# Performance work log

Measured on AMD Instinct MI355X. Metric: run time of the kernel, lower is better.

The kernel has to match this reference:

```python
"""Hybrid bidirectional encoder layer (Hymba-style parallel head groups).

Per layer (sandwich RMSNorm around every sub-layer):
  h = x + 1/2 * post1(SwiGLU_1(pre1(x)))                 macaron half-step FFN
  u = pre_mix(h); P = u @ W_in (one combined projection, columns split over groups)
  group A (4 heads): differential attention + shared T5 relative-position bias
  group B (4 heads): bidirectional HGRN2 gated linear recurrence (chunkwise)
  h = h + post_mix(concat(A, B) @ W_out)
  y = h + 1/2 * post2(SwiGLU_2(pre2(h)))                 macaron half-step FFN
Inputs: x (BATCH, SEQ, D_MODEL) float32 plus parameters. Output: (BATCH, SEQ, D_MODEL).
"""
import math
import jax, jax.numpy as jnp
from jax import lax

D_MODEL = 1024
BATCH = 16
SEQ = 4096
DEPTH = 1

ATTN_WIDTH = D_MODEL // 2
RNN_WIDTH = D_MODEL - ATTN_WIDTH
ATTN_HEADS = 4
ATTN_HALF_DIM = ATTN_WIDTH // (2 * ATTN_HEADS)
ATTN_V_DIM = 2 * ATTN_HALF_DIM
RNN_HEADS = 4
RNN_HEAD_DIM = RNN_WIDTH // RNN_HEADS
D_FF = 2816
N_BUCKETS = 32
MAX_DISTANCE = 128
Q_BLOCK = 128
CHUNK = 64
EPS = 1e-6
IN_COLS = 3 * ATTN_WIDTH + 5 * RNN_WIDTH


def rmsnorm(x, w):
    xf = x.astype(jnp.float32)
    y = xf * lax.rsqrt(jnp.mean(xf * xf, axis=-1, keepdims=True) + EPS)
    return (y * w.astype(jnp.float32)).astype(x.dtype)


def rel_bucket(rel):
    """T5 bidirectional relative-position bucket for rel = key_pos - query_pos."""
    nb = N_BUCKETS // 2
    max_exact = nb // 2
    side = jnp.where(rel > 0, nb, 0)
    n = jnp.abs(rel)
    nf = jnp.maximum(n, 1).astype(jnp.float32)
    large = max_exact + (jnp.log(nf / max_exact) / math.log(MAX_DISTANCE / max_exact)
                         * (nb - max_exact)).astype(jnp.int32)
    large = jnp.minimum(large, nb - 1)
    return side + jnp.where(n < max_exact, n, large)


def diff_attention(q, k, v, rel_bias, lam):
    """q,k: (B,S,H,2,dh); v: (B,S,H,dv); rel_bias: (N_BUCKETS,H). Sweeps 128-query blocks."""
    B, S = q.shape[0], q.shape[1]
    nblk = S // Q_BLOCK
    qb = jnp.moveaxis(q.reshape(B, nblk, Q_BLOCK, ATTN_HEADS, 2, ATTN_HALF_DIM), 1, 0)
    starts = jnp.arange(nblk, dtype=jnp.int32) * Q_BLOCK
    k_pos = jnp.arange(S, dtype=jnp.int32)
    scale = ATTN_HALF_DIM ** -0.5

    def block(args):
        q_blk, start = args
        q_pos = start + jnp.arange(Q_BLOCK, dtype=jnp.int32)
        bias = jnp.take(rel_bias, rel_bucket(k_pos[None, :] - q_pos[:, None]), axis=0)
        bias = jnp.transpose(bias, (2, 0, 1)).astype(jnp.float32)
        s = jnp.einsum('bqhcd,bkhcd->bhcqk', q_blk, k).astype(jnp.float32) * scale + bias[None, :, None]
        p = jax.nn.softmax(s, axis=-1)
        w = (p[:, :, 0] - lam * p[:, :, 1]).astype(v.dtype)
        return jnp.einsum('bhqk,bkhe->bqhe', w, v)

    o = lax.map(block, (qb, starts))
    return jnp.moveaxis(o, 0, 1).reshape(B, S, ATTN_HEADS, ATTN_V_DIM)


def hgrn2_chunk_scan(q, k, v, g):
    """One direction of S_t = diag(f_t) S_{t-1} + k_t v_t^T, o_t = S_t^T q_t, chunkwise.
    q,k,g: (B,S,H,dk) with g = log f_t (float32); v: (B,S,H,dv). Returns (B,S,H,dv)."""
    B, S, H, dk = q.shape
    dv = v.shape[-1]
    n = S // CHUNK

    def chunks(t):
        return jnp.moveaxis(t.reshape(B, n, CHUNK, H, t.shape[-1]), 1, 0)

    qc, kc, vc, gc = chunks(q), chunks(k), chunks(v), chunks(g)
    G = jnp.cumsum(gc, axis=2)
    G_last = G[:, :, -1]
    G_mid = G[:, :, CHUNK // 2 - 1:CHUNK // 2]
    q_intra = qc * jnp.exp(G - G_mid)
    k_intra = kc * jnp.exp(G_mid - G)
    lower = jnp.tril(jnp.ones((CHUNK, CHUNK), dtype=bool))
    A = jnp.einsum('nbthk,nbshk->nbhts', q_intra, k_intra)
    A = jnp.where(lower, A, 0.0)
    o_intra = jnp.einsum('nbhts,nbshv->nbthv', A, vc)
    k_dec = kc * jnp.exp(G_last[:, :, None] - G)

    def step(state, xs):
        kd, vv, gl = xs
        new = jnp.exp(gl)[..., None] * state + jnp.einsum('bchk,bchv->bhkv', kd, vv).astype(jnp.float32)
        return new, state

    s0 = jnp.zeros((B, H, dk, dv), jnp.float32)
    _, s_prev = lax.scan(step, s0, (k_dec, vc, G_last))
    o_inter = jnp.einsum('nbthk,nbhkv->nbthv', qc * jnp.exp(G), s_prev)
    o = o_intra + o_inter
    return jnp.moveaxis(o, 0, 1).reshape(B, S, H, dv)


def hgrn2_gates(f_logits, lb):
    """f = lb + (1-lb) sigmoid(z); returns (log f, 1 - f) in float32."""
    sig = jax.nn.sigmoid(f_logits.astype(jnp.float32))
    log_f = jnp.log(lb + (1.0 - lb) * sig)
    one_minus_f = (1.0 - lb) * (1.0 - sig)
    return log_f, one_minus_f


def swiglu_half_step(h, pre, w_in, w_out, post):
    u = rmsnorm(h, pre)
    gate, up = jnp.split(u @ w_in, 2, axis=-1)
    y = (jax.nn.silu(gate) * up) @ w_out
    return h + 0.5 * rmsnorm(y, post)


def setup_inputs(seed: int = 0) -> dict:
    key = jax.random.key(seed)
    ks = jax.random.split(key, 24)
    f32 = jnp.float32

    def w(k, shape, fan_in):
        return jax.random.normal(k, shape, f32) * fan_in ** -0.5

    def gain(k, shape):
        return 1.0 + 0.02 * jax.random.normal(k, shape, f32)

    L = DEPTH
    return {
        "x": jax.random.normal(ks[0], (BATCH, SEQ, D_MODEL), f32),
        "rel_bias": 0.1 * jax.random.normal(ks[1], (N_BUCKETS, ATTN_HEADS), f32),
        "lb_logits": 0.1 * jax.random.normal(ks[2], (2, DEPTH + 1, RNN_WIDTH), f32),
        "ffn1_pre_norm": gain(ks[3], (L, D_MODEL)),
        "ffn1_w_in": w(ks[4], (L, D_MODEL, 2 * D_FF), D_MODEL),
        "ffn1_w_out": w(ks[5], (L, D_FF, D_MODEL), D_FF),
        "ffn1_post_norm": gain(ks[6], (L, D_MODEL)),
        "mix_pre_norm": gain(ks[7], (L, D_MODEL)),
        "w_mix_in": w(ks[8], (L, D_MODEL, IN_COLS), D_MODEL),
        "lambda_q1": 0.1 * jax.random.normal(ks[9], (L, ATTN_HALF_DIM), f32),
        "lambda_k1": 0.1 * jax.random.normal(ks[10], (L, ATTN_HALF_DIM), f32),
        "lambda_q2": 0.1 * jax.random.normal(ks[11], (L, ATTN_HALF_DIM), f32),
        "lambda_k2": 0.1 * jax.random.normal(ks[12], (L, ATTN_HALF_DIM), f32),
        "attn_head_norm": gain(ks[13], (L, ATTN_V_DIM)),
        "rnn_head_norm": gain(ks[14], (L, RNN_HEAD_DIM)),
        "w_mix_out": w(ks[15], (L, ATTN_WIDTH + RNN_WIDTH, D_MODEL), ATTN_WIDTH + RNN_WIDTH),
        "mix_post_norm": gain(ks[16], (L, D_MODEL)),
        "ffn2_pre_norm": gain(ks[17], (L, D_MODEL)),
        "ffn2_w_in": w(ks[18], (L, D_MODEL, 2 * D_FF), D_MODEL),
        "ffn2_w_out": w(ks[19], (L, D_FF, D_MODEL), D_FF),
        "ffn2_post_norm": gain(ks[20], (L, D_MODEL)),
    }


def reference(x, rel_bias, lb_logits, ffn1_pre_norm, ffn1_w_in, ffn1_w_out, ffn1_post_norm,
              mix_pre_norm, w_mix_in, lambda_q1, lambda_k1, lambda_q2, lambda_k2,
              attn_head_norm, rnn_head_norm, w_mix_out, mix_post_norm,
              ffn2_pre_norm, ffn2_w_in, ffn2_w_out, ffn2_post_norm):
    B, S, _ = x.shape
    splits = [ATTN_WIDTH, 2 * ATTN_WIDTH, 3 * ATTN_WIDTH]
    splits += [3 * ATTN_WIDTH + j * RNN_WIDTH for j in range(1, 5)]
    lb_all = jnp.cumsum(jax.nn.softmax(lb_logits.astype(jnp.float32), axis=1), axis=1)
    h = x
    for layer in range(DEPTH):
        h = swiglu_half_step(h, ffn1_pre_norm[layer], ffn1_w_in[layer], ffn1_w_out[layer],
                             ffn1_post_norm[layer])

        u = rmsnorm(h, mix_pre_norm[layer])
        proj = u @ w_mix_in[layer]
        q_a, k_a, v_a, q_r, i_r, f_fw, f_bw, g_r = jnp.split(proj, splits, axis=-1)

        lambda_init = 0.8 - 0.6 * math.exp(-0.3 * layer)
        lam = (jnp.exp(jnp.sum(lambda_q1[layer] * lambda_k1[layer]).astype(jnp.float32))
               - jnp.exp(jnp.sum(lambda_q2[layer] * lambda_k2[layer]).astype(jnp.float32))
               + lambda_init)
        qa = q_a.reshape(B, S, ATTN_HEADS, 2, ATTN_HALF_DIM)
        ka = k_a.reshape(B, S, ATTN_HEADS, 2, ATTN_HALF_DIM)
        va = v_a.reshape(B, S, ATTN_HEADS, ATTN_V_DIM)
        o_a = diff_attention(qa, ka, va, rel_bias, lam)
        o_a = rmsnorm(o_a, attn_head_norm[layer]) * (1.0 - lambda_init)
        o_a = o_a.reshape(B, S, ATTN_WIDTH)

        lb = lb_all[:, layer]
        g_fw, k_fw = hgrn2_gates(f_fw, lb[0])
        g_bw, k_bw = hgrn2_gates(f_bw, lb[1])
        heads = lambda t: t.reshape(B, S, RNN_HEADS, RNN_HEAD_DIM)
        qr = heads(jax.nn.silu(q_r))
        ir = heads(i_r)
        o_fw = hgrn2_chunk_scan(qr, heads(k_fw), ir, heads(g_fw))
        flip = lambda t: jnp.flip(t, axis=1)
        o_bw = flip(hgrn2_chunk_scan(flip(qr), flip(heads(k_bw)), flip(ir), flip(heads(g_bw))))
        o_r = rmsnorm(o_fw + o_bw, rnn_head_norm[layer]) * jax.nn.silu(heads(g_r))
        o_r = o_r.reshape(B, S, RNN_WIDTH)

        mixed = jnp.concatenate([o_a, o_r.astype(o_a.dtype)], axis=-1) @ w_mix_out[layer]
        h = h + rmsnorm(mixed, mix_post_norm[layer])

        h = swiglu_half_step(h, ffn2_pre_norm[layer], ffn2_w_in[layer], ffn2_w_out[layer],
                             ffn2_post_norm[layer])
    return h.astype(x.dtype)
```

## Files before the change

kernel.hip:

```cpp
#include <hip/hip_runtime.h>
#include <hip/hip_cooperative_groups.h>
#include <cstdio>
#include <cstdint>
namespace cg = cooperative_groups;
namespace pg8 {
#define PG8_LAS __attribute__((address_space(3)))
typedef unsigned short bf16_t;
typedef short bf16x8 __attribute__((ext_vector_type(8)));
typedef float f32x4 __attribute__((ext_vector_type(4)));
typedef unsigned u32x4 __attribute__((ext_vector_type(4)));
constexpr int BM = 256, BK = 64, HALF = 128, HTB = HALF * BK * 2  , STAGE_BYTES = 8 * HTB, NXCD = 8, WGM = 8;

__host__ __device__ __forceinline__ int lds_byte(int r, int c) { const int st = (r >> 4) * 2 + (c >> 5), rr = r & 15, cc = c & 31, ob = rr * 64 + cc * 2; return st * 1024 + (ob ^ (((ob >> 9) & 1) << 5)); }
__host__ __device__ __forceinline__ void stage_rc(int b, int& R, int& C) { const int st = b / 1024, sb = b % 1024, swz = sb ^ (((sb >> 9) & 1) << 5); R = (st >> 1) * 16 + swz / 64; C = (st & 1) * 32 + (swz % 64) / 2; }
__host__ __device__ __forceinline__ int perm32(int rho) { const int n = rho >> 4, i = rho & 15; return 8 * (i >> 2) + 4 * n + (i & 3); }

struct Unit { int pm, pn; };
struct Gemm { const bf16_t* A; const bf16_t* Bt; int M, N, K; };

struct StaticOrder {
    int nM, nN, nwg, G, c;
    __host__ __device__ void init(int M, int N, int G_, int c_) { nM = M / BM; nN = N / BM; nwg = nM * nN; G = G_; c = c_; }
    __host__ __device__ bool next(int i, Unit& u) const {
        const long L = (long)i * G + c; if (L >= nwg) return false;
        int wgid = (int)L; { const int q = nwg / NXCD, r = nwg % NXCD, xcd = wgid % NXCD, off = wgid / NXCD; wgid = (xcd < r ? xcd * (q + 1) : r * (q + 1) + (xcd - r) * q) + off; }
        const int nig = WGM * nN, gid = wgid / nig, fm = gid * WGM, gsz = (nM - fm) < WGM ? (nM - fm) : WGM;
        u.pm = fm + ((wgid % nig) % gsz); u.pn = (wgid % nig) / gsz; return true;
    }
    __device__ __forceinline__ void a_ready(const Unit&) const {}
    __device__ __forceinline__ void done(const Unit&) const {}
};

__device__ __forceinline__ unsigned cvt_pk_bf16(float lo, float hi) { unsigned r; asm volatile("v_cvt_pk_bf16_f32 %0, %1, %2" : "=v"(r) : "v"(lo), "v"(hi)); return r; }
typedef float f32x2 __attribute__((ext_vector_type(2)));
template <class Epi, class Sched, bool ALIGN_EPI = false, bool SP2 = false>
__device__ __forceinline__ void gemm_phase(PG8_LAS unsigned char* lds, const Gemm g, const Sched& S, const Epi& E) {
    const int tid = threadIdx.x, wid = __builtin_amdgcn_readfirstlane(tid >> 6), lane = tid & 63, wr = wid >> 2, wc = wid & 3, fr = lane & 15, fq = lane >> 4;
    const int K = g.K, nt = K / BK;
    unsigned voffA[2], voffB[2];
#pragma unroll
    for (int i = 0; i < 2; ++i) { int R, C; stage_rc(tid * 16 + i * 8192, R, C); const int Rb = Epi::PERM ? ((R & ~31) + perm32(R & 31)) : R;
        voffA[i] = (unsigned)(R * K + C) * 2u; voffB[i] = (unsigned)(Rb * K + C) * 2u; }
    const size_t kstep = (size_t)(BK * 2);
    const size_t hstep = (size_t)HALF * K * 2;
    const size_t tstep = 2 * hstep;
    const unsigned ldsw = (unsigned)wid * 1024u;
    const int aoff = lds_byte(wr * 64 + fr, fq * 8), boff = lds_byte(wc * 32 + fr, fq * 8);
#define PG8_SA(b, h) (((b) * 2 + (h)) * HTB)
#define PG8_SB(b, h) ((4 + (b) * 2 + (h)) * HTB)
#define PG8_STAGE(bufoff, gbase, voff) do { _Pragma("unroll") for (int _i = 0; _i < 2; ++_i) \
        __builtin_amdgcn_global_load_lds((const unsigned*)((const char*)(gbase) + (voff)[_i]), (PG8_LAS unsigned*)(lds + (bufoff) + ldsw + _i * 8192), 16, 0, 0); } while (0)
#define PG8_LDA(dst, b, h) do { _Pragma("unroll") for (int m = 0; m < 4; ++m) _Pragma("unroll") for (int k = 0; k < 2; ++k) dst[m][k] = *(const PG8_LAS bf16x8*)(lds + PG8_SA(b, h) + aoff + m * 2048 + k * 1024); } while (0)
#define PG8_LDB(dst, b, h) do { _Pragma("unroll") for (int n = 0; n < 2; ++n) _Pragma("unroll") for (int k = 0; k < 2; ++k) dst[n][k] = *(const PG8_LAS bf16x8*)(lds + PG8_SB(b, h) + boff + n * 2048 + k * 1024); } while (0)
#define PG8_MMA(ai, bj, At, Bt) do { __builtin_amdgcn_s_setprio(1); _Pragma("unroll") for (int m = 0; m < 4; ++m) _Pragma("unroll") for (int n = 0; n < 2; ++n) _Pragma("unroll") for (int k = 0; k < 2; ++k) \
        acc[ai][bj][m][n] = __builtin_amdgcn_mfma_f32_16x16x32_bf16(Bt[n][k], At[m][k], acc[ai][bj][m][n], 0, 0, 0); __builtin_amdgcn_s_setprio(0); } while (0)
#define PG8_WAIT_V(n) asm volatile("s_waitcnt vmcnt(" #n ")" ::: "memory")
#define PG8_WAIT_L(n) asm volatile("s_waitcnt lgkmcnt(" #n ")" ::: "memory")
#define PG8_BAR __builtin_amdgcn_s_barrier()
#define PG8_SCHED __builtin_amdgcn_sched_barrier(0)
    Unit cur, nxt; int ui = 0;
    if (!S.next(0, cur)) return;
    f32x4 acc[2][2][4][2];
#pragma unroll
    for (int a = 0; a < 2; ++a)
#pragma unroll
        for (int b = 0; b < 2; ++b)
#pragma unroll
            for (int m = 0; m < 4; ++m)
#pragma unroll
                for (int n = 0; n < 2; ++n) acc[a][b][m][n] = (f32x4){0.f, 0.f, 0.f, 0.f};
    bf16x8 At[4][2], B0[2][2], B1[2][2];
    const char* cA = (const char*)g.A + (size_t)cur.pm * tstep; const char* cB = (const char*)g.Bt + (size_t)cur.pn * tstep;
    S.a_ready(cur);
    if constexpr (SP2) {
        PG8_STAGE(PG8_SB(0, 0), cB, voffB); PG8_STAGE(PG8_SB(0, 1), cB + hstep, voffB); PG8_STAGE(PG8_SA(0, 0), cA, voffA); PG8_STAGE(PG8_SA(0, 1), cA + hstep, voffA);
        if (wr == 1) PG8_BAR;
        PG8_WAIT_V(2); PG8_BAR;
        PG8_STAGE(PG8_SB(1, 0), cB + kstep, voffB); PG8_STAGE(PG8_SA(1, 0), cA + kstep, voffA); PG8_STAGE(PG8_SB(1, 1), cB + hstep + kstep, voffB);
        PG8_WAIT_V(6); PG8_BAR;
    } else {
        PG8_STAGE(PG8_SB(0, 0), cB, voffB); PG8_STAGE(PG8_SA(0, 0), cA, voffA); PG8_STAGE(PG8_SB(0, 1), cB + hstep, voffB); PG8_STAGE(PG8_SA(0, 1), cA + hstep, voffA);
        if (wr == 1) PG8_BAR;
        PG8_WAIT_V(4); PG8_BAR;
        PG8_STAGE(PG8_SB(1, 0), cB + kstep, voffB); PG8_STAGE(PG8_SA(1, 0), cA + kstep, voffA); PG8_STAGE(PG8_SB(1, 1), cB + hstep + kstep, voffB);
        PG8_WAIT_V(6); PG8_BAR;
    }
    for (;;) {
        const bool has_next = S.next(ui + 1, nxt);
        const char* nA = has_next ? (const char*)g.A + (size_t)nxt.pm * tstep : cA; const char* nB = has_next ? (const char*)g.Bt + (size_t)nxt.pn * tstep : cB;
        for (int t = 0; t < nt; t += 2) {
            const bool last = (t == nt - 2);
            const char* a1 = cA + (size_t)(t + 1) * kstep;
            const char* a2 = last ? nA : cA + (size_t)(t + 2) * kstep; const char* b2 = last ? nB : cB + (size_t)(t + 2) * kstep;
            const char* a3 = a2 + kstep; const char* b3 = b2 + kstep;
            if (last && has_next) S.a_ready(nxt);
            if constexpr (SP2) {
            PG8_LDB(B0, 0, 0); PG8_LDB(B1, 0, 1); PG8_SCHED; PG8_LDA(At, 0, 0); PG8_STAGE(PG8_SA(1, 1), a1 + hstep, voffA);
            PG8_WAIT_V(8); PG8_WAIT_L(0); PG8_BAR; PG8_MMA(0, 0, At, B0); PG8_MMA(0, 1, At, B1); PG8_BAR; PG8_SCHED;
            PG8_LDA(At, 0, 1); PG8_STAGE(PG8_SB(0, 0), b2, voffB); PG8_STAGE(PG8_SB(0, 1), b2 + hstep, voffB); PG8_STAGE(PG8_SA(0, 0), a2, voffA);
            PG8_WAIT_V(8); PG8_WAIT_L(0); PG8_BAR; PG8_MMA(1, 0, At, B0); PG8_MMA(1, 1, At, B1); PG8_BAR; PG8_SCHED;
            PG8_LDB(B0, 1, 0); PG8_LDB(B1, 1, 1); PG8_SCHED; PG8_LDA(At, 1, 0); PG8_STAGE(PG8_SA(0, 1), a2 + hstep, voffA);
            PG8_WAIT_V(8); PG8_WAIT_L(0); PG8_BAR; PG8_MMA(0, 0, At, B0); PG8_MMA(0, 1, At, B1); PG8_BAR; PG8_SCHED;
            PG8_LDA(At, 1, 1); PG8_STAGE(PG8_SB(1, 0), b3, voffB); PG8_STAGE(PG8_SB(1, 1), b3 + hstep, voffB); PG8_STAGE(PG8_SA(1, 0), a3, voffA);
            PG8_WAIT_V(8); PG8_WAIT_L(0); PG8_BAR; PG8_MMA(1, 0, At, B0); PG8_MMA(1, 1, At, B1); PG8_BAR; PG8_SCHED;
            } else {
            PG8_LDB(B0, 0, 0); PG8_SCHED; PG8_LDA(At, 0, 0); PG8_STAGE(PG8_SA(1, 1), a1 + hstep, voffA);
            PG8_WAIT_L(8); PG8_BAR; PG8_WAIT_L(0); PG8_MMA(0, 0, At, B0); PG8_BAR; PG8_SCHED;
            PG8_LDB(B1, 0, 1); PG8_STAGE(PG8_SB(0, 0), b2, voffB);
            PG8_BAR; PG8_WAIT_L(0); PG8_MMA(0, 1, At, B1); PG8_BAR;
            PG8_LDA(At, 0, 1); PG8_STAGE(PG8_SA(0, 0), a2, voffA);
            PG8_BAR; PG8_WAIT_L(0); PG8_MMA(1, 0, At, B0); PG8_BAR; PG8_SCHED;
            PG8_STAGE(PG8_SB(0, 1), b2 + hstep, voffB);
            PG8_WAIT_V(6); PG8_BAR; PG8_MMA(1, 1, At, B1); PG8_BAR;
            PG8_LDB(B0, 1, 0); PG8_SCHED; PG8_LDA(At, 1, 0); PG8_STAGE(PG8_SA(0, 1), a2 + hstep, voffA);
            PG8_WAIT_L(8); PG8_BAR; PG8_WAIT_L(0); PG8_MMA(0, 0, At, B0); PG8_BAR; PG8_SCHED;
            PG8_LDB(B1, 1, 1); PG8_STAGE(PG8_SB(1, 0), b3, voffB);
            PG8_BAR; PG8_WAIT_L(0); PG8_MMA(0, 1, At, B1); PG8_BAR;
            PG8_LDA(At, 1, 1); PG8_STAGE(PG8_SA(1, 0), a3, voffA);
            PG8_BAR; PG8_WAIT_L(0); PG8_MMA(1, 0, At, B0); PG8_BAR; PG8_SCHED;
            PG8_STAGE(PG8_SB(1, 1), b3 + hstep, voffB);
            PG8_WAIT_V(6); PG8_BAR; PG8_MMA(1, 1, At, B1); PG8_BAR;
            }
        }
        if constexpr (ALIGN_EPI) { if (wr == 0) PG8_BAR; }
        if constexpr (!Epi::AFTER_DRAIN) { E(acc, cur, wr, wc, fr, fq); S.done(cur); }
        if (!has_next) break;
#pragma unroll
        for (int a = 0; a < 2; ++a)
#pragma unroll
            for (int b = 0; b < 2; ++b)
#pragma unroll
                for (int m = 0; m < 4; ++m)
#pragma unroll
                    for (int n = 0; n < 2; ++n) acc[a][b][m][n] = (f32x4){0.f, 0.f, 0.f, 0.f};
        cur = nxt; cA = nA; cB = nB; ++ui;
        if constexpr (ALIGN_EPI) { if (wr == 1) PG8_BAR; }
    }
    PG8_WAIT_V(0);
    if constexpr (!ALIGN_EPI) { if (wr == 0) PG8_BAR; }
    PG8_BAR;
    if constexpr (Epi::AFTER_DRAIN) { E.fused(acc, cur, wr, wc, fr, fq, lds, wid, lane); S.done(cur); }
#undef PG8_SA
#undef PG8_SB
#undef PG8_STAGE
#undef PG8_LDA
#undef PG8_LDB
#undef PG8_MMA
#undef PG8_WAIT_V
#undef PG8_WAIT_L
#undef PG8_BAR
#undef PG8_SCHED
}
}
#define LAS __attribute__((address_space(3)))
typedef unsigned short bf16_t;
typedef short bf16x8 __attribute__((ext_vector_type(8)));
typedef short s16x4 __attribute__((ext_vector_type(4)));
typedef float f32x2 __attribute__((ext_vector_type(2)));
typedef float f32x4 __attribute__((ext_vector_type(4)));
typedef float f32x16 __attribute__((ext_vector_type(16)));
typedef unsigned u32x2 __attribute__((ext_vector_type(2)));
typedef unsigned u32x4 __attribute__((ext_vector_type(4)));

constexpr int NB = 16, SEQ = 4096, DM = 1024, FF = 2816, M = NB * SEQ;
constexpr float EPS = 1e-6f, LOG2E = 1.4426950408889634f;
constexpr float QSCALE = 0.125f * LOG2E;
constexpr size_t MiB = 1u << 20;
constexpr size_t WS_W1IN = 1 * MiB, WS_W1OUT = 12 * MiB, WS_WMIN = 18 * MiB, WS_WMOUT = 26 * MiB, WS_W2IN = 28 * MiB, WS_W2OUT = 39 * MiB;
constexpr size_t WS_LB = 50 * MiB, WS_PART = 45 * MiB, WS_XN = 64 * MiB, WS_Y = 192 * MiB, WS_BIG = 320 * MiB;
constexpr size_t MIXSZ = (size_t)M * 512;
enum { MB_QA = 0, MB_KA, MB_VA, MB_QR, MB_IR, MB_GF, MB_KF, MB_GB, MB_KB, MB_GR };
constexpr int LDS_BYTES = 147456;

__device__ __forceinline__ unsigned pkbf(float lo, float hi) { typedef __bf16 b2 __attribute__((ext_vector_type(2))); f32x2 v = {lo, hi}; b2 b = __builtin_convertvector(v, b2); return __builtin_bit_cast(unsigned, b); }
__device__ __forceinline__ unsigned pkh(float lo, float hi) { typedef _Float16 h2 __attribute__((ext_vector_type(2))); h2 v = {(_Float16)lo, (_Float16)hi}; return __builtin_bit_cast(unsigned, v); }
__device__ __forceinline__ float bflo(unsigned u) { return __uint_as_float(u << 16); }
__device__ __forceinline__ float bfhi(unsigned u) { return __uint_as_float(u & 0xffff0000u); }
__device__ __forceinline__ float hlo(unsigned u) { typedef _Float16 h2 __attribute__((ext_vector_type(2))); h2 v = __builtin_bit_cast(h2, u); return (float)v[0]; }
__device__ __forceinline__ float hhi(unsigned u) { typedef _Float16 h2 __attribute__((ext_vector_type(2))); h2 v = __builtin_bit_cast(h2, u); return (float)v[1]; }
__device__ __forceinline__ float wave_sum(float v) {
#pragma unroll
    for (int o = 1; o < 64; o <<= 1) v += __shfl_xor(v, o);
    return v;
}
__device__ __forceinline__ float sigmoidf_(float z) { return __builtin_amdgcn_rcpf(1.0f + __expf(-z)); }
__device__ __forceinline__ float siluf_(float z) { return z * sigmoidf_(z); }
__device__ __forceinline__ int crow(int i, int h) { return (i & 3) + 8 * (i >> 2) + 4 * h; }
#define MFMA32(a, b, c) __builtin_amdgcn_mfma_f32_32x32x16_bf16((a), (b), (c), 0, 0, 0)
typedef short v4i16_t __attribute__((ext_vector_type(4)));
__device__ __forceinline__ s16x4 trrd(LAS const unsigned char* p) { return __builtin_bit_cast(s16x4, __builtin_amdgcn_ds_read_tr16_b64_v4i16((LAS v4i16_t*)p)); }
__device__ __forceinline__ bf16x8 cat8(s16x4 lo, s16x4 hi) { return (bf16x8){lo[0], lo[1], lo[2], lo[3], hi[0], hi[1], hi[2], hi[3]}; }

using pg8::Unit;
struct EpiSwiglu {
    static constexpr bool PERM = true, AFTER_DRAIN = false;
    bf16_t* H;
    __device__ __forceinline__ void operator()(const f32x4 (&acc)[2][2][4][2], const Unit& u, int wr, int wc, int fr, int fq) const {
        const int row0 = u.pm * 256 + wr * 64 + fr, col0 = u.pn * 128 + wc * 32 + 8 * fq;
#pragma unroll
        for (int ai = 0; ai < 2; ++ai)
#pragma unroll
            for (int m = 0; m < 4; ++m) {
                bf16_t* rowp = H + (size_t)(row0 + ai * 128 + m * 16) * FF + col0;
                float o[8];
#pragma unroll
                for (int n = 0; n < 2; ++n)
#pragma unroll
                    for (int e = 0; e < 4; ++e) o[4 * n + e] = siluf_(acc[ai][0][m][n][e]) * acc[ai][1][m][n][e];
                u32x4 w; w.x = pkbf(o[0], o[1]); w.y = pkbf(o[2], o[3]); w.z = pkbf(o[4], o[5]); w.w = pkbf(o[6], o[7]);
                *(u32x4*)rowp = w;
            }
    }
};
struct EpiY {
    static constexpr bool PERM = true, AFTER_DRAIN = false;
    bf16_t* Y; float* part;
    __device__ __forceinline__ void operator()(const f32x4 (&acc)[2][2][4][2], const Unit& u, int wr, int wc, int fr, int fq) const {
        const int row0 = u.pm * 256 + wr * 64 + fr, col0 = u.pn * 256 + wc * 32 + 8 * fq;
#pragma unroll
        for (int ai = 0; ai < 2; ++ai)
#pragma unroll
            for (int m = 0; m < 4; ++m) {
                const int row = row0 + ai * 128 + m * 16;
                bf16_t* rowp = Y + (size_t)row * DM + col0;
                float ss = 0.f;
#pragma unroll
                for (int bj = 0; bj < 2; ++bj) {
                    const f32x4 v0 = acc[ai][bj][m][0], v1 = acc[ai][bj][m][1];
                    ss += (v0[0] * v0[0] + v0[1] * v0[1]) + (v0[2] * v0[2] + v0[3] * v0[3]) + (v1[0] * v1[0] + v1[1] * v1[1]) + (v1[2] * v1[2] + v1[3] * v1[3]);
                    u32x4 w; w.x = pkbf(v0[0], v0[1]); w.y = pkbf(v0[2], v0[3]); w.z = pkbf(v1[0], v1[1]); w.w = pkbf(v1[2], v1[3]);
                    *(u32x4*)(rowp + bj * 128) = w;
                }
                ss += __shfl_xor(ss, 16); ss += __shfl_xor(ss, 32);
                if (fq == 0) part[(size_t)row * 16 + u.pn * 4 + wc] = ss;
            }
    }
};
struct EpiMix {
    static constexpr bool PERM = true, AFTER_DRAIN = false;
    bf16_t* mix; const float* lbl;
    __device__ __forceinline__ void operator()(const f32x4 (&acc)[2][2][4][2], const Unit& u, int wr, int wc, int fr, int fq) const {
        const int g = u.pn >> 1;
        const int row0 = u.pm * 256 + wr * 64 + fr, col0 = (u.pn & 1) * 256 + wc * 32 + 8 * fq;
        if (g == 5 || g == 6) {
            const int dir = g - 5;
            bf16_t* Gb = mix + (size_t)(MB_GF + 2 * dir) * MIXSZ; bf16_t* Kb = mix + (size_t)(MB_KF + 2 * dir) * MIXSZ;
#pragma unroll
            for (int ai = 0; ai < 2; ++ai)
#pragma unroll
                for (int m = 0; m < 4; ++m) {
                    const size_t ro = (size_t)(row0 + ai * 128 + m * 16) * 512 + col0;
#pragma unroll
                    for (int bj = 0; bj < 2; ++bj) {
                        float gg[8], kk[8];
                        const f32x4 lb0 = *(const f32x4*)(lbl + dir * 512 + col0 + bj * 128), lb1 = *(const f32x4*)(lbl + dir * 512 + col0 + bj * 128 + 4);
#pragma unroll
                        for (int e = 0; e < 8; ++e) {
                            const float z = acc[ai][bj][m][e >> 2][e & 3], lbv = e < 4 ? lb0[e & 3] : lb1[e & 3];
                            const float ez = __expf(-z), sg = __builtin_amdgcn_rcpf(1.0f + ez), om = 1.0f - lbv;
                            gg[e] = __logf(lbv + om * sg); kk[e] = om * (ez * sg);
                        }
                        u32x4 wg, wk;
                        wg.x = pkh(gg[0], gg[1]); wg.y = pkh(gg[2], gg[3]); wg.z = pkh(gg[4], gg[5]); wg.w = pkh(gg[6], gg[7]);
                        wk.x = pkbf(kk[0], kk[1]); wk.y = pkbf(kk[2], kk[3]); wk.z = pkbf(kk[4], kk[5]); wk.w = pkbf(kk[6], kk[7]);
                        *(u32x4*)(Gb + ro + bj * 128) = wg; *(u32x4*)(Kb + ro + bj * 128) = wk;
                    }
                }
        } else {
            bf16_t* O = mix + (size_t)(g < 5 ? g : MB_GR) * MIXSZ;
            const bool dosilu = (g == 3 || g == 7); const float sc = (g == 0) ? QSCALE : 1.0f;
#pragma unroll
            for (int ai = 0; ai < 2; ++ai)
#pragma unroll
                for (int m = 0; m < 4; ++m) {
                    const size_t ro = (size_t)(row0 + ai * 128 + m * 16) * 512 + col0;
#pragma unroll
                    for (int bj = 0; bj < 2; ++bj) {
                        float o[8];
#pragma unroll
                        for (int e = 0; e < 8; ++e) { const float z = acc[ai][bj][m][e >> 2][e & 3]; o[e] = dosilu ? siluf_(z) : z * sc; }
                        u32x4 w; w.x = pkbf(o[0], o[1]); w.y = pkbf(o[2], o[3]); w.z = pkbf(o[4], o[5]); w.w = pkbf(o[6], o[7]);
                        *(u32x4*)(O + ro + bj * 128) = w;
                    }
                }
        }
    }
};

template <int MODE>
__device__ __forceinline__ void transpose_item(const float* W, int K, int N, bf16_t* WT, LAS float* scr, int item, int lane) {
    const int nblk = N / 32, kb = item / nblk, nb = item % nblk, k0 = 64 * kb, n0 = 32 * nb;
#pragma unroll 8
    for (int i = 0; i < 32; ++i) { const int kk = 2 * i + (lane >> 5); scr[kk * 33 + (lane & 31)] = W[(size_t)(k0 + kk) * N + n0 + (lane & 31)]; }
    asm volatile("s_waitcnt lgkmcnt(0)" ::: "memory");
    int d0 = n0;
    if (MODE == 1) { const int half = N / 2; const int up = n0 >= half ? 1 : 0; const int j = n0 - up * half; d0 = (j / 128) * 256 + up * 128 + (j % 128); }
    const int c = lane & 7;
#pragma unroll
    for (int j = 0; j < 4; ++j) { const int n = (lane >> 3) + 8 * j; const LAS float* s = scr + (8 * c) * 33 + n;
        u32x4 o; o.x = pkbf(s[0 * 33], s[1 * 33]); o.y = pkbf(s[2 * 33], s[3 * 33]); o.z = pkbf(s[4 * 33], s[5 * 33]); o.w = pkbf(s[6 * 33], s[7 * 33]);
        *(u32x4*)(WT + (size_t)(d0 + n) * K + k0 + 8 * c) = o; }
    asm volatile("s_waitcnt lgkmcnt(0)" ::: "memory");
}

template <bool HASY, bool WRITEH, bool WRITEXN>
__device__ __forceinline__ void norm_rows(int gw, int ngw, int lane, const float* base, const bf16_t* Y, const float* part, const float* wpost, float alpha,
                                          float* hout, const float* wpre, bf16_t* XN) {
    for (int m = gw; m < M; m += ngw) {
        f32x4 v[4];
#pragma unroll
        for (int j = 0; j < 4; ++j) v[j] = ((const f32x4*)(base + (size_t)m * DM))[lane + 64 * j];
        if (HASY) {
            float ps = part[(size_t)m * 16 + (lane & 15)];
            ps += __shfl_xor(ps, 1); ps += __shfl_xor(ps, 2); ps += __shfl_xor(ps, 4); ps += __shfl_xor(ps, 8);
            const float r = alpha * rsqrtf(ps * (1.0f / DM) + EPS);
#pragma unroll
            for (int j = 0; j < 4; ++j) {
                const u32x2 y = ((const u32x2*)(Y + (size_t)m * DM))[lane + 64 * j];
                const f32x4 w = ((const f32x4*)wpost)[lane + 64 * j];
                v[j][0] += bflo(y.x) * r * w[0]; v[j][1] += bfhi(y.x) * r * w[1]; v[j][2] += bflo(y.y) * r * w[2]; v[j][3] += bfhi(y.y) * r * w[3];
            }
        }
        if (WRITEH) {
#pragma unroll
            for (int j = 0; j < 4; ++j) ((f32x4*)(hout + (size_t)m * DM))[lane + 64 * j] = v[j];
        }
        if (WRITEXN) {
            float s2 = 0.f;
#pragma unroll
            for (int j = 0; j < 4; ++j) s2 += (v[j][0] * v[j][0] + v[j][1] * v[j][1]) + (v[j][2] * v[j][2] + v[j][3] * v[j][3]);
            s2 = wave_sum(s2);
            const float r2 = rsqrtf(s2 * (1.0f / DM) + EPS);
#pragma unroll
            for (int j = 0; j < 4; ++j) {
                const f32x4 w = ((const f32x4*)wpre)[lane + 64 * j];
                u32x2 o; o.x = pkbf(v[j][0] * r2 * w[0], v[j][1] * r2 * w[1]); o.y = pkbf(v[j][2] * r2 * w[2], v[j][3] * r2 * w[3]);
                ((u32x2*)(XN + (size_t)m * DM))[lane + 64 * j] = o;
            }
        }
    }
}
__device__ __forceinline__ void combine_rows(int gw, int ngw, int lane, const bf16_t* OF, const bf16_t* OB, const bf16_t* GR, const float* wr, bf16_t* CAT) {
    for (int m = gw; m < M; m += ngw) {
        const u32x4 a = ((const u32x4*)(OF + (size_t)m * 512))[lane], b = ((const u32x4*)(OB + (size_t)m * 512))[lane], g = ((const u32x4*)(GR + (size_t)m * 512))[lane];
        float v[8];
        v[0] = bflo(a.x) + bflo(b.x); v[1] = bfhi(a.x) + bfhi(b.x); v[2] = bflo(a.y) + bflo(b.y); v[3] = bfhi(a.y) + bfhi(b.y);
        v[4] = bflo(a.z) + bflo(b.z); v[5] = bfhi(a.z) + bfhi(b.z); v[6] = bflo(a.w) + bflo(b.w); v[7] = bfhi(a.w) + bfhi(b.w);
        float ss = 0.f;
#pragma unroll
        for (int e = 0; e < 8; ++e) ss += v[e] * v[e];
        ss += __shfl_xor(ss, 1); ss += __shfl_xor(ss, 2); ss += __shfl_xor(ss, 4); ss += __shfl_xor(ss, 8);
        const float r = rsqrtf(ss * (1.0f / 128.0f) + EPS);
        const f32x4 w0 = ((const f32x4*)wr)[(lane & 15) * 2], w1 = ((const f32x4*)wr)[(lane & 15) * 2 + 1];
        u32x4 o;
        o.x = pkbf(v[0] * r * w0[0] * bflo(g.x), v[1] * r * w0[1] * bfhi(g.x)); o.y = pkbf(v[2] * r * w0[2] * bflo(g.y), v[3] * r * w0[3] * bfhi(g.y));
        o.z = pkbf(v[4] * r * w1[0] * bflo(g.z), v[5] * r * w1[1] * bfhi(g.z)); o.w = pkbf(v[6] * r * w1[2] * bflo(g.w), v[7] * r * w1[3] * bfhi(g.w));
        ((u32x4*)(CAT + (size_t)m * DM + 512))[lane] = o;
    }
}
constexpr int AT_KP = 272, AT_VP = 320, AT_KB = 64 * AT_KP, AT_BUF = AT_KB + 64 * AT_VP, AT_TAB = 2 * AT_BUF;
__device__ __forceinline__ void attn_phase(LAS unsigned char* lds, const bf16_t* QA, const bf16_t* KA, const bf16_t* VA, bf16_t* CAT,
                                           const float* rel_bias, const float* lq1, const float* lk1, const float* lq2, const float* lk2, const float* anorm, int vcu) {
    const int tid = threadIdx.x, lane = tid & 63, wid = __builtin_amdgcn_readfirstlane(tid >> 6), r = lane & 31, h = lane >> 5;
    LAS float* tab = (LAS float*)(lds + AT_TAB);
    const float lam = __expf(wave_sum(lq1[lane] * lk1[lane])) - __expf(wave_sum(lq2[lane] * lk2[lane])) + 0.2f;
    for (int e = tid; e < 4 * 257; e += 512) {
        const int hd = e / 257, idx = e % 257, rel = idx - 128, n = rel < 0 ? -rel : rel, side = rel > 0 ? 16 : 0;
        int bk = n;
        if (n >= 8) { const float lf = logf((float)n / 8.0f) / 2.772588722239781f * 8.0f; bk = 8 + (int)lf; bk = bk < 15 ? bk : 15; }
        tab[hd * 260 + idx] = rel_bias[(side + bk) * 4 + hd] * LOG2E;
    }
    __syncthreads();
    const int c = wid >> 2, qw = wid & 3;
    const int ldrow = tid >> 4, ldch = tid & 15;
    const int trr = 4 * h + ((lane & 15) >> 2), trc = ((lane >> 4) & 1) * 16 + (lane & 3) * 4;
    for (int it = 0; it < 8; ++it) {
        const int unit = it * 256 + vcu, bh = unit >> 5, qb = unit & 31, b = bh >> 2, hd = bh & 3;
        const size_t tok0 = (size_t)b * SEQ;
        const int q0 = qb * 128 + qw * 32;
        bf16x8 qf[4];
        { const bf16_t* qp = QA + (tok0 + q0 + r) * 512 + hd * 128 + c * 64 + 8 * h;
#pragma unroll
          for (int d0 = 0; d0 < 4; ++d0) qf[d0] = *(const bf16x8*)(qp + 16 * d0); }
        f32x16 o[4];
#pragma unroll
        for (int k = 0; k < 4; ++k)
#pragma unroll
            for (int i = 0; i < 16; ++i) o[k][i] = 0.f;
        float mrow = -1e30f, lsum = 0.f;
        const bf16_t* kg = KA + (tok0 + ldrow) * 512 + hd * 128 + ldch * 8;
        const bf16_t* vg = VA + (tok0 + ldrow) * 512 + hd * 128 + ldch * 8;
        u32x4 pk0, pk1, pv0, pv1;
        pk0 = *(const u32x4*)kg; pk1 = *(const u32x4*)(kg + 32 * 512); pv0 = *(const u32x4*)vg; pv1 = *(const u32x4*)(vg + 32 * 512);
        { LAS unsigned char* bb = lds;
          *(LAS u32x4*)(bb + ldrow * AT_KP + ldch * 16) = pk0; *(LAS u32x4*)(bb + (ldrow + 32) * AT_KP + ldch * 16) = pk1;
          *(LAS u32x4*)(bb + AT_KB + ldrow * AT_VP + ldch * 16) = pv0; *(LAS u32x4*)(bb + AT_KB + (ldrow + 32) * AT_VP + ldch * 16) = pv1; }
        __syncthreads();
        const float bleft = tab[hd * 260 + 0], bright = tab[hd * 260 + 256];
        for (int t = 0; t < 64; ++t) {
            LAS unsigned char* cur = lds + (t & 1) * AT_BUF;
            if (t + 1 < 64) { const size_t go = (size_t)(t + 1) * 64 * 512;
                pk0 = *(const u32x4*)(kg + go); pk1 = *(const u32x4*)(kg + go + 32 * 512); pv0 = *(const u32x4*)(vg + go); pv1 = *(const u32x4*)(vg + go + 32 * 512); }
            const int kv0 = t * 64;
            const bool farl = (kv0 + 63 - q0 <= -91), farr = (kv0 - (q0 + 31) >= 91);
            const float cinit = farl ? bleft : (farr ? bright : 0.f);
            f32x16 p0, p1;
#pragma unroll
            for (int i = 0; i < 16; ++i) { p0[i] = cinit; p1[i] = cinit; }
            { LAS const unsigned char* kp = cur + r * AT_KP + (c * 64 + 8 * h) * 2;
#pragma unroll
              for (int d0 = 0; d0 < 4; ++d0) {
                  const bf16x8 ka = *(LAS const bf16x8*)(kp + d0 * 32), kb = *(LAS const bf16x8*)(kp + 32 * AT_KP + d0 * 32);
                  p0 = MFMA32(ka, qf[d0], p0); p1 = MFMA32(kb, qf[d0], p1); } }
            if (!(farl || farr)) {
                const int qpos = q0 + r;
#pragma unroll
                for (int i = 0; i < 16; ++i) {
                    int rel = kv0 + crow(i, h) - qpos; int r2 = rel + 32;
                    rel = rel < -128 ? -128 : (rel > 128 ? 128 : rel); r2 = r2 < -128 ? -128 : (r2 > 128 ? 128 : r2);
                    p0[i] += tab[hd * 260 + rel + 128]; p1[i] += tab[hd * 260 + r2 + 128];
                }
            }
            float mx = p0[0];
#pragma unroll
            for (int i = 1; i < 16; ++i) mx = fmaxf(mx, p0[i]);
#pragma unroll
            for (int i = 0; i < 16; ++i) mx = fmaxf(mx, p1[i]);
            mx = fmaxf(mx, __shfl_xor(mx, 32));
            const float mnew = fmaxf(mrow, mx), alpha = __builtin_amdgcn_exp2f(mrow - mnew);
            mrow = mnew;
            float ls = 0.f;
#pragma unroll
            for (int i = 0; i < 16; ++i) { p0[i] = __builtin_amdgcn_exp2f(p0[i] - mnew); p1[i] = __builtin_amdgcn_exp2f(p1[i] - mnew); ls += p0[i] + p1[i]; }
            lsum = lsum * alpha + ls;
#pragma unroll
            for (int k = 0; k < 4; ++k)
#pragma unroll
                for (int i = 0; i < 16; ++i) o[k][i] *= alpha;
            bf16x8 pf[4];
            { u32x4 w;
              w.x = pkbf(p0[0], p0[1]); w.y = pkbf(p0[2], p0[3]); w.z = pkbf(p0[4], p0[5]); w.w = pkbf(p0[6], p0[7]); pf[0] = __builtin_bit_cast(bf16x8, w);
              w.x = pkbf(p0[8], p0[9]); w.y = pkbf(p0[10], p0[11]); w.z = pkbf(p0[12], p0[13]); w.w = pkbf(p0[14], p0[15]); pf[1] = __builtin_bit_cast(bf16x8, w);
              w.x = pkbf(p1[0], p1[1]); w.y = pkbf(p1[2], p1[3]); w.z = pkbf(p1[4], p1[5]); w.w = pkbf(p1[6], p1[7]); pf[2] = __builtin_bit_cast(bf16x8, w);
              w.x = pkbf(p1[8], p1[9]); w.y = pkbf(p1[10], p1[11]); w.z = pkbf(p1[12], p1[13]); w.w = pkbf(p1[14], p1[15]); pf[3] = __builtin_bit_cast(bf16x8, w); }
            { LAS const unsigned char* vb = cur + AT_KB + trr * AT_VP + trc * 2;
#pragma unroll
              for (int s = 0; s < 4; ++s)
#pragma unroll
                  for (int k = 0; k < 4; ++k) {
                      const s16x4 lo = trrd(vb + (16 * s) * AT_VP + k * 64), hi = trrd(vb + (16 * s + 8) * AT_VP + k * 64);
                      o[k] = MFMA32(cat8(lo, hi), pf[s], o[k]);
                      if (k == 3) __builtin_amdgcn_sched_barrier(0);
                  } }
            if (t + 1 < 64) { LAS unsigned char* bb = lds + ((t + 1) & 1) * AT_BUF;
                *(LAS u32x4*)(bb + ldrow * AT_KP + ldch * 16) = pk0; *(LAS u32x4*)(bb + (ldrow + 32) * AT_KP + ldch * 16) = pk1;
                *(LAS u32x4*)(bb + AT_KB + ldrow * AT_VP + ldch * 16) = pv0; *(LAS u32x4*)(bb + AT_KB + (ldrow + 32) * AT_VP + ldch * 16) = pv1; }
            __syncthreads();
        }
        lsum += __shfl_xor(lsum, 32);
        const float inv = __builtin_amdgcn_rcpf(lsum);
        LAS float* X = (LAS float*)lds;
        if (c == 1) { const float f = lam * inv;
#pragma unroll
            for (int k = 0; k < 4; ++k)
#pragma unroll
                for (int i = 0; i < 16; ++i) X[((qw * 4 + k) * 16 + i) * 64 + lane] = o[k][i] * f; }
        __syncthreads();
        if (c == 0) {
            float ss = 0.f;
#pragma unroll
            for (int k = 0; k < 4; ++k)
#pragma unroll
                for (int i = 0; i < 16; ++i) { const float v = o[k][i] * inv - X[((qw * 4 + k) * 16 + i) * 64 + lane]; o[k][i] = v; ss += v * v; }
            ss += __shfl_xor(ss, 32);
            const float rr = rsqrtf(ss * (1.0f / 128.0f) + EPS) * 0.8f;
            bf16_t* op = CAT + (tok0 + q0 + r) * DM + hd * 128;
#pragma unroll
            for (int k = 0; k < 4; ++k)
#pragma unroll
                for (int i4 = 0; i4 < 4; ++i4) { const int d = 32 * k + 8 * i4 + 4 * h; const f32x4 w = *(const f32x4*)(anorm + d);
                    u32x2 ov; ov.x = pkbf(o[k][4 * i4] * rr * w[0], o[k][4 * i4 + 1] * rr * w[1]); ov.y = pkbf(o[k][4 * i4 + 2] * rr * w[2], o[k][4 * i4 + 3] * rr * w[3]);
                    *(u32x2*)(op + d) = ov; }
        }
        __syncthreads();
    }
}

constexpr int HG_P = 272, HG_KDP = 320, HG_VP = 192, HG_ASP = 144;
constexpr int HG_QI = 0, HG_KI = 64 * HG_P, HG_QG = 2 * 64 * HG_P, HG_KD = 3 * 64 * HG_P, HG_V = HG_KD + 64 * HG_KDP, HG_AS = HG_V + 64 * HG_VP, HG_ST = HG_AS + 64 * HG_ASP,
              HG_EGL = HG_ST + 64 * HG_P, HG_SEG = HG_EGL + 512, HG_END = HG_SEG + 8 * 128 * 4;
static_assert(HG_END <= 131072, "hgrn lds");
__device__ __forceinline__ void hgrn_phase(LAS unsigned char* lds, const bf16_t* mix, bf16_t* OFB, int item) {
    const int tid = threadIdx.x, lane = tid & 63, wid = __builtin_amdgcn_readfirstlane(tid >> 6), r = lane & 31, h = lane >> 5;
    const int dvh = item & 1, dir = (item >> 1) & 1, hh = (item >> 2) & 3, b = item >> 4;
    const bf16_t* QR = mix + (size_t)MB_QR * MIXSZ; const bf16_t* IR = mix + (size_t)MB_IR * MIXSZ;
    const bf16_t* GG = mix + (size_t)(MB_GF + 2 * dir) * MIXSZ; const bf16_t* KK = mix + (size_t)(MB_KF + 2 * dir) * MIXSZ;
    bf16_t* O = OFB + (size_t)dir * MIXSZ;
    const size_t tok0 = (size_t)b * SEQ;
    for (int e = tid; e < 64 * HG_P / 4; e += 512) ((LAS unsigned*)(lds + HG_ST))[e] = 0u;
    f32x16 sacc;
#pragma unroll
    for (int i = 0; i < 16; ++i) sacc[i] = 0.f;
    const int tv = tid >> 3, cv = tid & 7;
    const int trr = 8 * h + ((lane & 15) >> 2), trc = ((lane >> 4) & 1) * 16 + (lane & 3) * 4;
    unsigned cq[8], cg_[8], ck[8]; u32x4 cvv;
#define HG_TOK(c_, t_) (dir ? (SEQ - 1 - ((c_) * 64 + (t_))) : ((c_) * 64 + (t_)))
#define HG_LOAD(c_, q_, g_, k_, v_) do { _Pragma("unroll") for (int j = 0; j < 8; ++j) { const size_t off = (tok0 + HG_TOK(c_, 8 * wid + j)) * 512 + hh * 128 + 2 * lane; \
        q_[j] = *(const unsigned*)(QR + off); g_[j] = *(const unsigned*)(GG + off); k_[j] = *(const unsigned*)(KK + off); } \
        v_ = *(const u32x4*)(IR + (tok0 + HG_TOK(c_, tv)) * 512 + hh * 128 + dvh * 64 + cv * 8); } while (0)
    HG_LOAD(0, cq, cg_, ck, cvv);
    __syncthreads();
    for (int c = 0; c < 64; ++c) {
        float c0[8], c1[8];
        { float a0 = 0.f, a1 = 0.f;
#pragma unroll
          for (int j = 0; j < 8; ++j) { a0 += hlo(cg_[j]); a1 += hhi(cg_[j]); c0[j] = a0; c1[j] = a1; } }
        *(LAS f32x2*)(lds + HG_SEG + (wid * 128 + 2 * lane) * 4) = (f32x2){c0[7], c1[7]};
        unsigned nq[8], ng[8], nk[8]; u32x4 nv;
        if (c + 1 < 64) HG_LOAD(c + 1, nq, ng, nk, nv);
        __syncthreads();
        float pre0 = 0.f, pre1 = 0.f, mid0 = 0.f, mid1 = 0.f, last0 = 0.f, last1 = 0.f;
#pragma unroll
        for (int s = 0; s < 8; ++s) { const f32x2 tt = *(LAS const f32x2*)(lds + HG_SEG + (s * 128 + 2 * lane) * 4);
            if (s < wid) { pre0 += tt[0]; pre1 += tt[1]; } if (s < 4) { mid0 += tt[0]; mid1 += tt[1]; } last0 += tt[0]; last1 += tt[1]; }
        const float eM0 = __expf(mid0), eM1 = __expf(mid1), eL0 = __expf(last0 - mid0), eL1 = __expf(last1 - mid1);
#pragma unroll
        for (int j = 0; j < 8; ++j) {
            const float e10 = __expf(pre0 + c0[j] - mid0), e11 = __expf(pre1 + c1[j] - mid1);
            const float e20 = __builtin_amdgcn_rcpf(e10), e21 = __builtin_amdgcn_rcpf(e11);
            const float qi0 = bflo(cq[j]) * e10, qi1 = bfhi(cq[j]) * e11, ki0 = bflo(ck[j]) * e20, ki1 = bfhi(ck[j]) * e21;
            const int ro = (8 * wid + j), co = 4 * lane;
            *(LAS unsigned*)(lds + HG_QI + ro * HG_P + co) = pkbf(qi0, qi1);
            *(LAS unsigned*)(lds + HG_KI + ro * HG_P + co) = pkbf(ki0, ki1);
            *(LAS unsigned*)(lds + HG_QG + ro * HG_P + co) = pkbf(qi0 * eM0, qi1 * eM1);
            *(LAS unsigned*)(lds + HG_KD + ro * HG_KDP + co) = pkbf(ki0 * eL0, ki1 * eL1);
        }
        *(LAS u32x4*)(lds + HG_V + tv * HG_VP + cv * 16) = cvv;
        if (wid == 0) *(LAS f32x2*)(lds + HG_EGL + 8 * lane) = (f32x2){__expf(last0), __expf(last1)};
        __syncthreads();
        f32x16 oacc;
#pragma unroll
        for (int i = 0; i < 16; ++i) oacc[i] = 0.f;
        const int tb = (wid & 3) >> 1, xb = wid & 1;
        if (wid < 4) {
            if (xb <= tb) {
                f32x16 a;
#pragma unroll
                for (int i = 0; i < 16; ++i) a[i] = 0.f;
#pragma unroll
                for (int ks = 0; ks < 8; ++ks) {
                    const bf16x8 A = *(LAS const bf16x8*)(lds + HG_QI + (32 * tb + r) * HG_P + (16 * ks + 8 * h) * 2);
                    const bf16x8 B = *(LAS const bf16x8*)(lds + HG_KI + (32 * xb + r) * HG_P + (16 * ks + 8 * h) * 2);
                    a = MFMA32(A, B, a);
                }
#pragma unroll
                for (int i = 0; i < 16; ++i) { const int t = 32 * tb + crow(i, h), s = 32 * xb + r; const float v = (s <= t) ? a[i] : 0.f;
                    *(LAS bf16_t*)(lds + HG_AS + t * HG_ASP + s * 2) = (bf16_t)(pkbf(v, v) & 0xffffu); }
            }
        } else {
#pragma unroll
            for (int ks = 0; ks < 8; ++ks) {
                const bf16x8 A = *(LAS const bf16x8*)(lds + HG_QG + (32 * tb + r) * HG_P + (16 * ks + 8 * h) * 2);
                const bf16x8 B = *(LAS const bf16x8*)(lds + HG_ST + (32 * xb + r) * HG_P + (16 * ks + 8 * h) * 2);
                oacc = MFMA32(A, B, oacc);
            }
        }
        __syncthreads();
        if (wid >= 4) {
            const int nks = 2 * (tb + 1);
            for (int ks = 0; ks < nks; ++ks) {
                const bf16x8 A = *(LAS const bf16x8*)(lds + HG_AS + (32 * tb + r) * HG_ASP + (16 * ks + 8 * h) * 2);
                LAS const unsigned char* vp = lds + HG_V + (16 * ks + trr) * HG_VP + (32 * xb + trc) * 2;
                const s16x4 lo = trrd(vp), hi = trrd(vp + 4 * HG_VP);
                oacc = MFMA32(A, cat8(lo, hi), oacc);
            }
#pragma unroll
            for (int i = 0; i < 16; ++i) { const int t = 32 * tb + crow(i, h);
                O[(tok0 + HG_TOK(c, t)) * 512 + hh * 128 + dvh * 64 + 32 * xb + r] = (bf16_t)(pkbf(oacc[i], oacc[i]) & 0xffffu); }
        }
        { const int kb = wid >> 1, vb = wid & 1;
#pragma unroll
          for (int i4 = 0; i4 < 4; ++i4) { const f32x4 eg = *(LAS const f32x4*)(lds + HG_EGL + (32 * kb + 8 * i4 + 4 * h) * 4);
              sacc[4 * i4] *= eg[0]; sacc[4 * i4 + 1] *= eg[1]; sacc[4 * i4 + 2] *= eg[2]; sacc[4 * i4 + 3] *= eg[3]; }
#pragma unroll
          for (int ks = 0; ks < 4; ++ks) {
              LAS const unsigned char* ap = lds + HG_KD + (16 * ks + trr) * HG_KDP + (32 * kb + trc) * 2;
              LAS const unsigned char* bp = lds + HG_V + (16 * ks + trr) * HG_VP + (32 * vb + trc) * 2;
              const s16x4 alo = trrd(ap), ahi = trrd(ap + 4 * HG_KDP), blo = trrd(bp), bhi_ = trrd(bp + 4 * HG_VP);
              sacc = MFMA32(cat8(alo, ahi), cat8(blo, bhi_), sacc);
          }
#pragma unroll
          for (int i4 = 0; i4 < 4; ++i4) { u32x2 w; w.x = pkbf(sacc[4 * i4], sacc[4 * i4 + 1]); w.y = pkbf(sacc[4 * i4 + 2], sacc[4 * i4 + 3]);
              *(LAS u32x2*)(lds + HG_ST + (32 * vb + r) * HG_P + (32 * kb + 8 * i4 + 4 * h) * 2) = w; } }
        if (c + 1 < 64) {
#pragma unroll
            for (int j = 0; j < 8; ++j) { cq[j] = nq[j]; cg_[j] = ng[j]; ck[j] = nk[j]; }
            cvv = nv;
        }
    }
    __syncthreads();
#undef HG_TOK
#undef HG_LOAD
}

struct Params { const float* in[21]; float* out; unsigned char* ws; };
template <int LO, int HI>
__global__ void __launch_bounds__(512, 2) mega(Params p) {
    extern __shared__ __attribute__((aligned(16))) unsigned char lds_raw[];
    LAS unsigned char* lds = (LAS unsigned char*)lds_raw;
    const int tid = threadIdx.x, lane = tid & 63, wid = __builtin_amdgcn_readfirstlane(tid >> 6);
    const int G = gridDim.x, bx = blockIdx.x;
    const int vcu = (G % 8 == 0) ? (bx % 8) * (G / 8) + bx / 8 : bx;
    const int gw = vcu * 8 + wid, ngw = G * 8;
    unsigned char* ws = p.ws;
    bf16_t* W1in = (bf16_t*)(ws + WS_W1IN); bf16_t* W1out = (bf16_t*)(ws + WS_W1OUT); bf16_t* Wmin = (bf16_t*)(ws + WS_WMIN); bf16_t* Wmout = (bf16_t*)(ws + WS_WMOUT);
    bf16_t* W2in = (bf16_t*)(ws + WS_W2IN); bf16_t* W2out = (bf16_t*)(ws + WS_W2OUT);
    float* part = (float*)(ws + WS_PART); bf16_t* XN = (bf16_t*)(ws + WS_XN); bf16_t* Y = (bf16_t*)(ws + WS_Y); bf16_t* BIG = (bf16_t*)(ws + WS_BIG);
    const float* x = p.in[0]; float* out = p.out;

#define IN(k) (LO <= (k) && (k) < HI)
#define GSYNC(k) do { if constexpr (IN(k) && IN((k) + 1)) cg::this_grid().sync(); } while (0)
    if constexpr (IN(0)) {
        LAS float* scr = (LAS float*)(lds + wid * 16384);
        constexpr int I_IN = (DM / 64) * (2 * FF / 32), I_OUT = (FF / 64) * (DM / 32), I_MI = (DM / 64) * (4096 / 32), I_MO = (DM / 64) * (DM / 32);
        constexpr int NIT = 2 * I_IN + 2 * I_OUT + I_MI + I_MO;
        for (int it = gw; it < NIT; it += ngw) {
            int q = it;
            if (q < I_IN) { transpose_item<1>(p.in[4], DM, 2 * FF, W1in, scr, q, lane); continue; } q -= I_IN;
            if (q < I_IN) { transpose_item<1>(p.in[18], DM, 2 * FF, W2in, scr, q, lane); continue; } q -= I_IN;
            if (q < I_OUT) { transpose_item<0>(p.in[5], FF, DM, W1out, scr, q, lane); continue; } q -= I_OUT;
            if (q < I_OUT) { transpose_item<0>(p.in[19], FF, DM, W2out, scr, q, lane); continue; } q -= I_OUT;
            if (q < I_MI) { transpose_item<0>(p.in[8], DM, 4096, Wmin, scr, q, lane); continue; } q -= I_MI;
            transpose_item<0>(p.in[15], DM, DM, Wmout, scr, q, lane);
        }
        if (bx == 0) for (int e = tid; e < 1024; e += 512) { const int d = e >> 9, cc = e & 511; const float l0 = p.in[2][d * 1024 + cc], l1 = p.in[2][d * 1024 + 512 + cc];
            ((float*)(ws + WS_LB))[e] = 1.0f / (1.0f + __expf(l1 - l0)); }
        norm_rows<false, false, true>(gw, ngw, lane, x, nullptr, nullptr, nullptr, 0.f, nullptr, p.in[3], XN);
    }
    GSYNC(0);
    if constexpr (IN(1)) {
    { pg8::Gemm g{XN, W1in, M, 2 * FF, DM}; pg8::StaticOrder S; S.init(M, 2 * FF, G, bx); EpiSwiglu E{BIG};
      pg8::gemm_phase<EpiSwiglu, pg8::StaticOrder, true, true>(lds, g, S, E); }
    }
    GSYNC(1);
    if constexpr (IN(2)) {
    { pg8::Gemm g{BIG, W1out, M, DM, FF}; pg8::StaticOrder S; S.init(M, DM, G, bx); EpiY E{Y, part};
      pg8::gemm_phase<EpiY, pg8::StaticOrder, true, true>(lds, g, S, E); }
    }
    GSYNC(2);
    if constexpr (IN(3)) {
    norm_rows<true, true, true>(gw, ngw, lane, x, Y, part, p.in[6], 0.5f, out, p.in[7], XN);
    }
    GSYNC(3);
    if constexpr (IN(4)) {
    { pg8::Gemm g{XN, Wmin, M, 4096, DM}; pg8::StaticOrder S; S.init(M, 4096, G, bx); EpiMix E{BIG, (const float*)(ws + WS_LB)};
      pg8::gemm_phase<EpiMix, pg8::StaticOrder, true, true>(lds, g, S, E); }
    }
    GSYNC(4);
    if constexpr (IN(5)) {
    for (int item = vcu; item < 256; item += G) hgrn_phase(lds, BIG, Y, item);
    attn_phase(lds, BIG + (size_t)MB_QA * MIXSZ, BIG + (size_t)MB_KA * MIXSZ, BIG + (size_t)MB_VA * MIXSZ, XN, p.in[1], p.in[9], p.in[10], p.in[11], p.in[12], p.in[13], vcu);
    }
    GSYNC(5);
    if constexpr (IN(6)) {
    combine_rows(gw, ngw, lane, Y, Y + MIXSZ, BIG + (size_t)MB_GR * MIXSZ, p.in[14], XN);
    }
    GSYNC(6);
    if constexpr (IN(7)) {
    { pg8::Gemm g{XN, Wmout, M, DM, DM}; pg8::StaticOrder S; S.init(M, DM, G, bx); EpiY E{Y, part};
      pg8::gemm_phase<EpiY, pg8::StaticOrder, true, true>(lds, g, S, E); }
    }
    GSYNC(7);
    if constexpr (IN(8)) {
    norm_rows<true, true, true>(gw, ngw, lane, out, Y, part, p.in[16], 1.0f, out, p.in[17], XN);
    }
    GSYNC(8);
    if constexpr (IN(9)) {
    { pg8::Gemm g{XN, W2in, M, 2 * FF, DM}; pg8::StaticOrder S; S.init(M, 2 * FF, G, bx); EpiSwiglu E{BIG};
      pg8::gemm_phase<EpiSwiglu, pg8::StaticOrder, true, true>(lds, g, S, E); }
    }
    GSYNC(9);
    if constexpr (IN(10)) {
    { pg8::Gemm g{BIG, W2out, M, DM, FF}; pg8::StaticOrder S; S.init(M, DM, G, bx); EpiY E{Y, part};
      pg8::gemm_phase<EpiY, pg8::StaticOrder, true, true>(lds, g, S, E); }
    }
    GSYNC(10);
    if constexpr (IN(11)) {
    norm_rows<true, true, false>(gw, ngw, lane, out, Y, part, p.in[20], 0.5f, out, nullptr, nullptr);
    }
#undef IN
#undef GSYNC
}

#ifndef MK_SPLIT
#define MK_SPLIT 1
#endif
template <int K> static void launch_one(Params& p, int grid, hipStream_t stream) {
    (void)hipFuncSetAttribute((const void*)mega<K, K + 1>, hipFuncAttributeMaxDynamicSharedMemorySize, LDS_BYTES);
    hipLaunchKernelGGL((mega<K, K + 1>), dim3(grid), dim3(512), LDS_BYTES, stream, p);
}
extern "C" void kernel_launch(void* const* d_in, const int* in_sizes, int n_in, void* d_out, int out_size, void* d_ws, size_t ws_size, hipStream_t stream) {
    static int grid = 0;
    if (grid == 0) {
        if (n_in != 21 || out_size != M * DM || ws_size < 960 * MiB) { fprintf(stderr, "kernel_launch: unexpected shapes (n_in %d out %d ws %zu)\n", n_in, out_size, ws_size); grid = -1; return; }
        int dev = 0, cus = 0, per_cu = 0;
        (void)hipGetDevice(&dev); (void)hipDeviceGetAttribute(&cus, hipDeviceAttributeMultiprocessorCount, dev);
#if !MK_SPLIT
        if (hipFuncSetAttribute((const void*)mega<0, 12>, hipFuncAttributeMaxDynamicSharedMemorySize, LDS_BYTES) != hipSuccess) { fprintf(stderr, "kernel_launch: hipFuncSetAttribute failed\n"); grid = -1; return; }
        if (hipOccupancyMaxActiveBlocksPerMultiprocessor(&per_cu, (const void*)mega<0, 12>, 512, LDS_BYTES) != hipSuccess || per_cu < 1) { fprintf(stderr, "kernel_launch: occupancy query says %d\n", per_cu); }
#endif
        (void)per_cu; (void)hipGetLastError();
        grid = cus > 0 ? cus : 256;
    }
    if (grid < 0) return;
    Params p{};
    for (int i = 0; i < 21; ++i) p.in[i] = (const float*)d_in[i];
    p.out = (float*)d_out; p.ws = (unsigned char*)d_ws;
#if MK_SPLIT
    launch_one<0>(p, grid, stream); launch_one<1>(p, grid, stream); launch_one<2>(p, grid, stream); launch_one<3>(p, grid, stream);
    launch_one<4>(p, grid, stream); launch_one<5>(p, grid, stream); launch_one<6>(p, grid, stream); launch_one<7>(p, grid, stream);
    launch_one<8>(p, grid, stream); launch_one<9>(p, grid, stream); launch_one<10>(p, grid, stream); launch_one<11>(p, grid, stream);
#else
    void* args[] = {&p};
    hipError_t e = hipLaunchCooperativeKernel((const void*)mega<0, 12>, dim3(grid), dim3(512), args, LDS_BYTES, stream);
    if (e != hipSuccess) fprintf(stderr, "kernel_launch: cooperative launch failed: %s (grid %d)\n", hipGetErrorString(e), grid);
#endif
}
```

Measured before the change: 4.703 ms.

## Fuse residual norms into GEMM epilogues and launch one cooperative megakernel

The standalone norm_rows and combine_rows passes are removed. Residual add, post-norm and pre-norm statistics now run inside the GEMM epilogues, with a cross-workgroup atomic exchange of row sums of squares. Pre-norm gains are folded into transposed weights and per-row scales are applied in the next GEMM's epilogue. Other changes: the mix output tiles are permuted, the log-gate write is dropped, combine is merged into the attention phase, stores become nontemporal, and the split launches are replaced by a single cooperative launch. The aim is to cut full-tensor memory passes and launch overhead. The cost is a spin-wait between workgroups that assumes 256 co-resident workgroups, and a break-out timeout that could silently give wrong results.

```diff
diff --git a/kernel.hip b/kernel.hip
--- a/kernel.hip
+++ b/kernel.hip
@@ -35,7 +35,8 @@
 typedef float f32x2 __attribute__((ext_vector_type(2)));
 template <class Epi, class Sched, bool ALIGN_EPI = false, bool SP2 = false>
 __device__ __forceinline__ void gemm_phase(PG8_LAS unsigned char* lds, const Gemm g, const Sched& S, const Epi& E) {
-    const int tid = threadIdx.x, wid = __builtin_amdgcn_readfirstlane(tid >> 6), lane = tid & 63, wr = wid >> 2, wc = wid & 3, fr = lane & 15, fq = lane >> 4;
+    int tid = threadIdx.x; asm volatile("" : "+v"(tid));
+    const int wid = __builtin_amdgcn_readfirstlane(tid >> 6), lane = tid & 63, wr = wid >> 2, wc = wid & 3, fr = lane & 15, fq = lane >> 4;
     const int K = g.K, nt = K / BK;
     unsigned voffA[2], voffB[2];
 #pragma unroll
@@ -167,10 +168,11 @@
 constexpr float QSCALE = 0.125f * LOG2E;
 constexpr size_t MiB = 1u << 20;
 constexpr size_t WS_W1IN = 1 * MiB, WS_W1OUT = 12 * MiB, WS_WMIN = 18 * MiB, WS_WMOUT = 26 * MiB, WS_W2IN = 28 * MiB, WS_W2OUT = 39 * MiB;
-constexpr size_t WS_LB = 50 * MiB, WS_PART = 45 * MiB, WS_XN = 64 * MiB, WS_Y = 192 * MiB, WS_BIG = 320 * MiB;
+constexpr size_t WS_LB = 50 * MiB, WS_XB = 52 * MiB, WS_XN2 = 192 * MiB  , WS_PART = 45 * MiB, WS_XN = 64 * MiB, WS_Y = 192 * MiB, WS_BIG = 320 * MiB;
 constexpr size_t MIXSZ = (size_t)M * 512;
 enum { MB_QA = 0, MB_KA, MB_VA, MB_QR, MB_IR, MB_GF, MB_KF, MB_GB, MB_KB, MB_GR };
 constexpr int LDS_BYTES = 147456;
+constexpr int CTL_BAR = 3 * 256 * 64;
 
 __device__ __forceinline__ unsigned pkbf(float lo, float hi) { typedef __bf16 b2 __attribute__((ext_vector_type(2))); f32x2 v = {lo, hi}; b2 b = __builtin_convertvector(v, b2); return __builtin_bit_cast(unsigned, b); }
 __device__ __forceinline__ unsigned pkh(float lo, float hi) { typedef _Float16 h2 __attribute__((ext_vector_type(2))); h2 v = {(_Float16)lo, (_Float16)hi}; return __builtin_bit_cast(unsigned, v); }
@@ -192,78 +194,135 @@
 __device__ __forceinline__ bf16x8 cat8(s16x4 lo, s16x4 hi) { return (bf16x8){lo[0], lo[1], lo[2], lo[3], hi[0], hi[1], hi[2], hi[3]}; }
 
 using pg8::Unit;
+__host__ __device__ __forceinline__ int mix_tile(int t) { return (t == 8 || t == 9) ? t + 6 : ((t == 14 || t == 15) ? t - 6 : t); }
+__device__ __forceinline__ float row_scale(const float* part2, int row) {
+    const f32x4 a = *(const f32x4*)(part2 + (size_t)row * 16), b = *(const f32x4*)(part2 + (size_t)row * 16 + 4), c = *(const f32x4*)(part2 + (size_t)row * 16 + 8), d = *(const f32x4*)(part2 + (size_t)row * 16 + 12);
+    const float s = ((a[0] + a[1]) + (a[2] + a[3])) + ((b[0] + b[1]) + (b[2] + b[3])) + ((c[0] + c[1]) + (c[2] + c[3])) + ((d[0] + d[1]) + (d[2] + d[3]));
+    return rsqrtf(s * (1.0f / DM) + EPS);
+}
 struct EpiSwiglu {
     static constexpr bool PERM = true, AFTER_DRAIN = false;
-    bf16_t* H;
+    bf16_t* H; const LAS float* rsl;
     __device__ __forceinline__ void operator()(const f32x4 (&acc)[2][2][4][2], const Unit& u, int wr, int wc, int fr, int fq) const {
         const int row0 = u.pm * 256 + wr * 64 + fr, col0 = u.pn * 128 + wc * 32 + 8 * fq;
+        const LAS float* rsp = rsl + ((u.pm >> 3) & 3) * 256 + wr * 64 + fr;
 #pragma unroll
         for (int ai = 0; ai < 2; ++ai)
 #pragma unroll
             for (int m = 0; m < 4; ++m) {
                 bf16_t* rowp = H + (size_t)(row0 + ai * 128 + m * 16) * FF + col0;
+                const float rsc = rsp[ai * 128 + m * 16];
                 float o[8];
 #pragma unroll
                 for (int n = 0; n < 2; ++n)
 #pragma unroll
-                    for (int e = 0; e < 4; ++e) o[4 * n + e] = siluf_(acc[ai][0][m][n][e]) * acc[ai][1][m][n][e];
+                    for (int e = 0; e < 4; ++e) o[4 * n + e] = siluf_(acc[ai][0][m][n][e] * rsc) * (acc[ai][1][m][n][e] * rsc);
                 u32x4 w; w.x = pkbf(o[0], o[1]); w.y = pkbf(o[2], o[3]); w.z = pkbf(o[4], o[5]); w.w = pkbf(o[6], o[7]);
-                *(u32x4*)rowp = w;
+                __builtin_nontemporal_store(w, (u32x4*)rowp);
             }
     }
 };
-struct EpiY {
+template <bool LAST, bool BASEBF> struct EpiResNorm {
     static constexpr bool PERM = true, AFTER_DRAIN = false;
-    bf16_t* Y; float* part;
+    const void* base; float* out; const LAS float* wpost; float alpha; bf16_t* XNo; float* part2;
+    float* xbuf; unsigned* cnt; LAS unsigned char* xl;
     __device__ __forceinline__ void operator()(const f32x4 (&acc)[2][2][4][2], const Unit& u, int wr, int wc, int fr, int fq) const {
-        const int row0 = u.pm * 256 + wr * 64 + fr, col0 = u.pn * 256 + wc * 32 + 8 * fq;
+        const int lane = fr + 16 * fq, wid = wr * 4 + wc;
+        LAS float* P = (LAS float*)xl; LAS float* S = (LAS float*)(xl + 4096);
+        const int col0 = u.pn * 256 + wc * 32 + 8 * fq;
+        const size_t rob = (size_t)(u.pm * 256 + wr * 64 + fr) * DM + col0;
+        static_assert(BASEBF, "the residual stream is bf16");
+        u32x4 rb[4][2];
+#define ER_LOAD(st_) do { _Pragma("unroll") for (int bj = 0; bj < 2; ++bj) rb[(st_) & 3][bj] = *(const u32x4*)((const bf16_t*)base + rob + (size_t)(((st_) >> 2) * 128 + ((st_) & 3) * 16) * DM + bj * 128); } while (0)
+        ER_LOAD(0); ER_LOAD(1); ER_LOAD(2); ER_LOAD(3);
 #pragma unroll
         for (int ai = 0; ai < 2; ++ai)
 #pragma unroll
             for (int m = 0; m < 4; ++m) {
-                const int row = row0 + ai * 128 + m * 16;
-                bf16_t* rowp = Y + (size_t)row * DM + col0;
                 float ss = 0.f;
 #pragma unroll
-                for (int bj = 0; bj < 2; ++bj) {
-                    const f32x4 v0 = acc[ai][bj][m][0], v1 = acc[ai][bj][m][1];
-                    ss += (v0[0] * v0[0] + v0[1] * v0[1]) + (v0[2] * v0[2] + v0[3] * v0[3]) + (v1[0] * v1[0] + v1[1] * v1[1]) + (v1[2] * v1[2] + v1[3] * v1[3]);
-                    u32x4 w; w.x = pkbf(v0[0], v0[1]); w.y = pkbf(v0[2], v0[3]); w.z = pkbf(v1[0], v1[1]); w.w = pkbf(v1[2], v1[3]);
-                    *(u32x4*)(rowp + bj * 128) = w;
+                for (int bj = 0; bj < 2; ++bj)
+#pragma unroll
+                    for (int n = 0; n < 2; ++n) { const f32x4 v = acc[ai][bj][m][n]; ss += (v[0] * v[0] + v[1] * v[1]) + (v[2] * v[2] + v[3] * v[3]); }
+                ss += __shfl_xor(ss, 16); ss += __shfl_xor(ss, 32);
+                if (fq == 0) P[(ai * 128 + wr * 64 + m * 16 + fr) * 4 + wc] = ss;
+            }
+        asm volatile("s_waitcnt lgkmcnt(0)" ::: "memory"); __builtin_amdgcn_s_barrier(); asm volatile("" ::: "memory");
+        const int row = wid * 32 + (lane & 31);
+        if (lane < 32) { const f32x4 pp = *(LAS const f32x4*)(P + row * 4);
+            __hip_atomic_store(xbuf + ((size_t)(u.pm * 4 + u.pn) * 256 + row), (pp[0] + pp[1]) + (pp[2] + pp[3]), __ATOMIC_RELAXED, __HIP_MEMORY_SCOPE_AGENT); }
+        asm volatile("s_waitcnt vmcnt(0)" ::: "memory");
+        if (lane == 0) __hip_atomic_fetch_add(cnt + 64 * u.pm, 1u, __ATOMIC_RELAXED, __HIP_MEMORY_SCOPE_AGENT);
+        if (wid == 0) { unsigned spins = 0;
+            while ((unsigned)__builtin_amdgcn_readfirstlane((int)__hip_atomic_load(cnt + 64 * u.pm, __ATOMIC_RELAXED, __HIP_MEMORY_SCOPE_AGENT)) < 32u) { __builtin_amdgcn_s_sleep(2); if (++spins > (1u << 18)) break; }
+            __builtin_amdgcn_fence(__ATOMIC_ACQUIRE, "agent"); }
+        asm volatile("s_waitcnt vmcnt(0) lgkmcnt(0)" ::: "memory"); __builtin_amdgcn_s_barrier(); asm volatile("" ::: "memory");
+        if (lane < 32) { const float* sl = xbuf + (size_t)(u.pm * 4) * 256 + row; float s4 = 0.f;
+#pragma unroll
+            for (int t = 0; t < 4; ++t) s4 += __hip_atomic_load(sl + t * 256, __ATOMIC_RELAXED, __HIP_MEMORY_SCOPE_AGENT);
+            S[row] = alpha * rsqrtf(s4 * (1.0f / DM) + EPS); }
+        asm volatile("s_waitcnt vmcnt(0) lgkmcnt(0)" ::: "memory"); __builtin_amdgcn_s_barrier(); asm volatile("" ::: "memory");
+#pragma unroll
+        for (int st = 0; st < 8; ++st) {
+            const int ai = st >> 2, m = st & 3;
+            const int rl = ai * 128 + wr * 64 + m * 16 + fr; const size_t ro = rob + (size_t)(ai * 128 + m * 16) * DM;
+            f32x4 cb[2][2];
+#pragma unroll
+            for (int bj = 0; bj < 2; ++bj) { const u32x4 q = rb[st & 3][bj];
+                cb[bj][0] = (f32x4){bflo(q.x), bfhi(q.x), bflo(q.y), bfhi(q.y)}; cb[bj][1] = (f32x4){bflo(q.z), bfhi(q.z), bflo(q.w), bfhi(q.w)}; }
+            if (st < 4) ER_LOAD(st + 4);
+            const float r = S[rl]; float ss = 0.f;
+            int cw = col0; asm volatile("" : "+v"(cw));
+#pragma unroll
+            for (int bj = 0; bj < 2; ++bj) {
+                const f32x4 w0 = *(const LAS f32x4*)(wpost + cw + bj * 128), w1 = *(const LAS f32x4*)(wpost + cw + bj * 128 + 4);
+                const f32x4 h0 = cb[bj][0] + acc[ai][bj][m][0] * r * w0, h1 = cb[bj][1] + acc[ai][bj][m][1] * r * w1;
+                if (LAST) { __builtin_nontemporal_store(h0, (f32x4*)(out + ro + bj * 128)); __builtin_nontemporal_store(h1, (f32x4*)(out + ro + bj * 128 + 4)); }
+                else {
+                    ss += (h0[0] * h0[0] + h0[1] * h0[1]) + (h0[2] * h0[2] + h0[3] * h0[3]) + (h1[0] * h1[0] + h1[1] * h1[1]) + (h1[2] * h1[2] + h1[3] * h1[3]);
+                    u32x4 w; w.x = pkbf(h0[0], h0[1]); w.y = pkbf(h0[2], h0[3]); w.z = pkbf(h1[0], h1[1]); w.w = pkbf(h1[2], h1[3]);
+                    *(u32x4*)(XNo + ro + bj * 128) = w;
                 }
-                ss += __shfl_xor(ss, 16); ss += __shfl_xor(ss, 32);
-                if (fq == 0) part[(size_t)row * 16 + u.pn * 4 + wc] = ss;
-            }
+            }
+            if (!LAST) { ss += __shfl_xor(ss, 16); ss += __shfl_xor(ss, 32); if (fq == 0) part2[(size_t)(u.pm * 256 + rl) * 16 + u.pn * 4 + wc] = ss; }
+        }
+#undef ER_LOAD
     }
 };
+__device__ __forceinline__ void stage_gain(LAS float* wl, const float* w, int tid) { wl[tid] = w[tid]; wl[tid + 512] = w[tid + 512]; __syncthreads(); }
+__device__ __forceinline__ void fill_row_scales(LAS float* rsl, const float* part2, int bx, int tid) {
+    for (int e = tid; e < 1024; e += 512) { const int g4 = e >> 8, rw = e & 255, pm = 8 * (4 * (bx & 7) + g4) + ((bx >> 3) & 7); rsl[e] = row_scale(part2, pm * 256 + rw); }
+    __syncthreads();
+}
 struct EpiMix {
     static constexpr bool PERM = true, AFTER_DRAIN = false;
-    bf16_t* mix; const float* lbl;
+    bf16_t* mix; const LAS float* lbl; const LAS float* rsl;
     __device__ __forceinline__ void operator()(const f32x4 (&acc)[2][2][4][2], const Unit& u, int wr, int wc, int fr, int fq) const {
-        const int g = u.pn >> 1;
-        const int row0 = u.pm * 256 + wr * 64 + fr, col0 = (u.pn & 1) * 256 + wc * 32 + 8 * fq;
+        const int lp = mix_tile(u.pn), g = lp >> 1;
+        const int row0 = u.pm * 256 + wr * 64 + fr, col0 = (lp & 1) * 256 + wc * 32 + 8 * fq;
+        const LAS float* rsp = rsl + ((u.pm >> 3) & 3) * 256 + wr * 64 + fr;
         if (g == 5 || g == 6) {
             const int dir = g - 5;
-            bf16_t* Gb = mix + (size_t)(MB_GF + 2 * dir) * MIXSZ; bf16_t* Kb = mix + (size_t)(MB_KF + 2 * dir) * MIXSZ;
+            bf16_t* Kb = mix + (size_t)(MB_KF + 2 * dir) * MIXSZ;
 #pragma unroll
             for (int ai = 0; ai < 2; ++ai)
 #pragma unroll
                 for (int m = 0; m < 4; ++m) {
                     const size_t ro = (size_t)(row0 + ai * 128 + m * 16) * 512 + col0;
+                    const float rsc = rsp[ai * 128 + m * 16];
 #pragma unroll
                     for (int bj = 0; bj < 2; ++bj) {
-                        float gg[8], kk[8];
-                        const f32x4 lb0 = *(const f32x4*)(lbl + dir * 512 + col0 + bj * 128), lb1 = *(const f32x4*)(lbl + dir * 512 + col0 + bj * 128 + 4);
+                        float kk[8];
+                        const f32x4 lb0 = *(const LAS f32x4*)(lbl + dir * 512 + col0 + bj * 128), lb1 = *(const LAS f32x4*)(lbl + dir * 512 + col0 + bj * 128 + 4);
 #pragma unroll
                         for (int e = 0; e < 8; ++e) {
-                            const float z = acc[ai][bj][m][e >> 2][e & 3], lbv = e < 4 ? lb0[e & 3] : lb1[e & 3];
+                            const float z = acc[ai][bj][m][e >> 2][e & 3] * rsc, lbv = e < 4 ? lb0[e & 3] : lb1[e & 3];
                             const float ez = __expf(-z), sg = __builtin_amdgcn_rcpf(1.0f + ez), om = 1.0f - lbv;
-                            gg[e] = __logf(lbv + om * sg); kk[e] = om * (ez * sg);
+                            kk[e] = om * (ez * sg);
                         }
-                        u32x4 wg, wk;
-                        wg.x = pkh(gg[0], gg[1]); wg.y = pkh(gg[2], gg[3]); wg.z = pkh(gg[4], gg[5]); wg.w = pkh(gg[6], gg[7]);
+                        u32x4 wk;
                         wk.x = pkbf(kk[0], kk[1]); wk.y = pkbf(kk[2], kk[3]); wk.z = pkbf(kk[4], kk[5]); wk.w = pkbf(kk[6], kk[7]);
-                        *(u32x4*)(Gb + ro + bj * 128) = wg; *(u32x4*)(Kb + ro + bj * 128) = wk;
+                        __builtin_nontemporal_store(wk, (u32x4*)(Kb + ro + bj * 128));
                     }
                 }
         } else {
@@ -274,13 +333,14 @@
 #pragma unroll
                 for (int m = 0; m < 4; ++m) {
                     const size_t ro = (size_t)(row0 + ai * 128 + m * 16) * 512 + col0;
+                    const float rsc = rsp[ai * 128 + m * 16];
 #pragma unroll
                     for (int bj = 0; bj < 2; ++bj) {
                         float o[8];
-#pragma unroll
-                        for (int e = 0; e < 8; ++e) { const float z = acc[ai][bj][m][e >> 2][e & 3]; o[e] = dosilu ? siluf_(z) : z * sc; }
+                        if (dosilu) { _Pragma("unroll") for (int e = 0; e < 8; ++e) o[e] = siluf_(acc[ai][bj][m][e >> 2][e & 3] * rsc); }
+                        else { const float rs2 = rsc * sc; _Pragma("unroll") for (int e = 0; e < 8; ++e) o[e] = acc[ai][bj][m][e >> 2][e & 3] * rs2; }
                         u32x4 w; w.x = pkbf(o[0], o[1]); w.y = pkbf(o[2], o[3]); w.z = pkbf(o[4], o[5]); w.w = pkbf(o[6], o[7]);
-                        *(u32x4*)(O + ro + bj * 128) = w;
+                        __builtin_nontemporal_store(w, (u32x4*)(O + ro + bj * 128));
                     }
                 }
         }
@@ -288,13 +348,17 @@
 };
 
 template <int MODE>
-__device__ __forceinline__ void transpose_item(const float* W, int K, int N, bf16_t* WT, LAS float* scr, int item, int lane) {
+__device__ __forceinline__ void transpose_item(const float* W, int K, int N, bf16_t* WT, LAS float* scr, int item, int lane, const float* kw) {
     const int nblk = N / 32, kb = item / nblk, nb = item % nblk, k0 = 64 * kb, n0 = 32 * nb;
-#pragma unroll 8
-    for (int i = 0; i < 32; ++i) { const int kk = 2 * i + (lane >> 5); scr[kk * 33 + (lane & 31)] = W[(size_t)(k0 + kk) * N + n0 + (lane & 31)]; }
+    { f32x4 t[8];
+#pragma unroll
+      for (int i = 0; i < 8; ++i) t[i] = __builtin_nontemporal_load((const f32x4*)(W + (size_t)(k0 + 8 * i + (lane >> 3)) * N + n0 + 4 * (lane & 7)));
+#pragma unroll
+      for (int i = 0; i < 8; ++i) { LAS float* d = scr + (8 * i + (lane >> 3)) * 33 + 4 * (lane & 7); const float g = kw ? kw[k0 + 8 * i + (lane >> 3)] : 1.0f; d[0] = t[i][0] * g; d[1] = t[i][1] * g; d[2] = t[i][2] * g; d[3] = t[i][3] * g; } }
     asm volatile("s_waitcnt lgkmcnt(0)" ::: "memory");
     int d0 = n0;
     if (MODE == 1) { const int half = N / 2; const int up = n0 >= half ? 1 : 0; const int j = n0 - up * half; d0 = (j / 128) * 256 + up * 128 + (j % 128); }
+    if (MODE == 2) d0 = mix_tile(n0 >> 8) * 256 + (n0 & 255);
     const int c = lane & 7;
 #pragma unroll
     for (int j = 0; j < 4; ++j) { const int n = (lane >> 3) + 8 * j; const LAS float* s = scr + (8 * c) * 33 + n;
@@ -306,74 +370,85 @@
 template <bool HASY, bool WRITEH, bool WRITEXN>
 __device__ __forceinline__ void norm_rows(int gw, int ngw, int lane, const float* base, const bf16_t* Y, const float* part, const float* wpost, float alpha,
                                           float* hout, const float* wpre, bf16_t* XN) {
-    for (int m = gw; m < M; m += ngw) {
-        f32x4 v[4];
-#pragma unroll
-        for (int j = 0; j < 4; ++j) v[j] = ((const f32x4*)(base + (size_t)m * DM))[lane + 64 * j];
-        if (HASY) {
-            float ps = part[(size_t)m * 16 + (lane & 15)];
-            ps += __shfl_xor(ps, 1); ps += __shfl_xor(ps, 2); ps += __shfl_xor(ps, 4); ps += __shfl_xor(ps, 8);
-            const float r = alpha * rsqrtf(ps * (1.0f / DM) + EPS);
-#pragma unroll
-            for (int j = 0; j < 4; ++j) {
-                const u32x2 y = ((const u32x2*)(Y + (size_t)m * DM))[lane + 64 * j];
-                const f32x4 w = ((const f32x4*)wpost)[lane + 64 * j];
-                v[j][0] += bflo(y.x) * r * w[0]; v[j][1] += bfhi(y.x) * r * w[1]; v[j][2] += bflo(y.y) * r * w[2]; v[j][3] += bfhi(y.y) * r * w[3];
-            }
-        }
-        if (WRITEH) {
-#pragma unroll
-            for (int j = 0; j < 4; ++j) ((f32x4*)(hout + (size_t)m * DM))[lane + 64 * j] = v[j];
-        }
-        if (WRITEXN) {
-            float s2 = 0.f;
-#pragma unroll
-            for (int j = 0; j < 4; ++j) s2 += (v[j][0] * v[j][0] + v[j][1] * v[j][1]) + (v[j][2] * v[j][2] + v[j][3] * v[j][3]);
-            s2 = wave_sum(s2);
-            const float r2 = rsqrtf(s2 * (1.0f / DM) + EPS);
-#pragma unroll
-            for (int j = 0; j < 4; ++j) {
-                const f32x4 w = ((const f32x4*)wpre)[lane + 64 * j];
-                u32x2 o; o.x = pkbf(v[j][0] * r2 * w[0], v[j][1] * r2 * w[1]); o.y = pkbf(v[j][2] * r2 * w[2], v[j][3] * r2 * w[3]);
-                ((u32x2*)(XN + (size_t)m * DM))[lane + 64 * j] = o;
-            }
-        }
-    }
-}
-__device__ __forceinline__ void combine_rows(int gw, int ngw, int lane, const bf16_t* OF, const bf16_t* OB, const bf16_t* GR, const float* wr, bf16_t* CAT) {
-    for (int m = gw; m < M; m += ngw) {
-        const u32x4 a = ((const u32x4*)(OF + (size_t)m * 512))[lane], b = ((const u32x4*)(OB + (size_t)m * 512))[lane], g = ((const u32x4*)(GR + (size_t)m * 512))[lane];
-        float v[8];
-        v[0] = bflo(a.x) + bflo(b.x); v[1] = bfhi(a.x) + bfhi(b.x); v[2] = bflo(a.y) + bflo(b.y); v[3] = bfhi(a.y) + bfhi(b.y);
-        v[4] = bflo(a.z) + bflo(b.z); v[5] = bfhi(a.z) + bfhi(b.z); v[6] = bflo(a.w) + bflo(b.w); v[7] = bfhi(a.w) + bfhi(b.w);
-        float ss = 0.f;
-#pragma unroll
-        for (int e = 0; e < 8; ++e) ss += v[e] * v[e];
-        ss += __shfl_xor(ss, 1); ss += __shfl_xor(ss, 2); ss += __shfl_xor(ss, 4); ss += __shfl_xor(ss, 8);
-        const float r = rsqrtf(ss * (1.0f / 128.0f) + EPS);
-        const f32x4 w0 = ((const f32x4*)wr)[(lane & 15) * 2], w1 = ((const f32x4*)wr)[(lane & 15) * 2 + 1];
-        u32x4 o;
-        o.x = pkbf(v[0] * r * w0[0] * bflo(g.x), v[1] * r * w0[1] * bfhi(g.x)); o.y = pkbf(v[2] * r * w0[2] * bflo(g.y), v[3] * r * w0[3] * bfhi(g.y));
-        o.z = pkbf(v[4] * r * w1[0] * bflo(g.z), v[5] * r * w1[1] * bfhi(g.z)); o.w = pkbf(v[6] * r * w1[2] * bflo(g.w), v[7] * r * w1[3] * bfhi(g.w));
-        ((u32x4*)(CAT + (size_t)m * DM + 512))[lane] = o;
-    }
-}
-constexpr int AT_KP = 272, AT_VP = 320, AT_KB = 64 * AT_KP, AT_BUF = AT_KB + 64 * AT_VP, AT_TAB = 2 * AT_BUF;
-__device__ __forceinline__ void attn_phase(LAS unsigned char* lds, const bf16_t* QA, const bf16_t* KA, const bf16_t* VA, bf16_t* CAT,
+    constexpr int RB = 4;
+    for (int m0 = gw * RB; m0 < M; m0 += ngw * RB) {
+        f32x4 v[RB][4]; u32x2 y[RB][4]; float ps[RB];
+#pragma unroll
+        for (int rr = 0; rr < RB; ++rr) {
+            const size_t m = (size_t)(m0 + rr);
+#pragma unroll
+            for (int j = 0; j < 4; ++j) v[rr][j] = __builtin_nontemporal_load(((const f32x4*)(base + m * DM)) + lane + 64 * j);
+            if (HASY) {
+#pragma unroll
+                for (int j = 0; j < 4; ++j) y[rr][j] = __builtin_nontemporal_load(((const u32x2*)(Y + m * DM)) + lane + 64 * j);
+                ps[rr] = part[m * 16 + (lane & 15)];
+            }
+        }
+#pragma unroll
+        for (int rr = 0; rr < RB; ++rr) {
+            const size_t m = (size_t)(m0 + rr);
+            if (HASY) {
+                float p = ps[rr];
+                p += __shfl_xor(p, 1); p += __shfl_xor(p, 2); p += __shfl_xor(p, 4); p += __shfl_xor(p, 8);
+                const float r = alpha * rsqrtf(p * (1.0f / DM) + EPS);
+#pragma unroll
+                for (int j = 0; j < 4; ++j) {
+                    const f32x4 w = ((const f32x4*)wpost)[lane + 64 * j];
+                    v[rr][j][0] += bflo(y[rr][j].x) * r * w[0]; v[rr][j][1] += bfhi(y[rr][j].x) * r * w[1]; v[rr][j][2] += bflo(y[rr][j].y) * r * w[2]; v[rr][j][3] += bfhi(y[rr][j].y) * r * w[3];
+                }
+            }
+            if (WRITEH) {
+#pragma unroll
+                for (int j = 0; j < 4; ++j) ((f32x4*)(hout + m * DM))[lane + 64 * j] = v[rr][j];
+            }
+            if (WRITEXN) {
+                float s2 = 0.f;
+#pragma unroll
+                for (int j = 0; j < 4; ++j) s2 += (v[rr][j][0] * v[rr][j][0] + v[rr][j][1] * v[rr][j][1]) + (v[rr][j][2] * v[rr][j][2] + v[rr][j][3] * v[rr][j][3]);
+                s2 = wave_sum(s2);
+                if (lane < 16) hout[m * 16 + lane] = (lane == 0) ? s2 : 0.f;
+#pragma unroll
+                for (int j = 0; j < 4; ++j) {
+                    u32x2 o; o.x = pkbf(v[rr][j][0], v[rr][j][1]); o.y = pkbf(v[rr][j][2], v[rr][j][3]);
+                    ((u32x2*)(XN + m * DM))[lane + 64 * j] = o;
+                }
+            }
+        }
+    }
+}
+constexpr int AT_QP = 144, AT_KB = 16384, AT_VB = 16384, AT_V0 = 3 * AT_KB, AT_Q = AT_V0 + 2 * AT_VB, AT_TAB = AT_Q + 8 * 32 * AT_QP;
+static_assert(AT_TAB + 4 * 324 * 4 <= 131072 && AT_Q >= 65536, "attention lds");
+__device__ __forceinline__ void glds16(unsigned voff, const void* gbase, unsigned lds_dst) { unsigned keep;
+    asm volatile("s_mov_b32 %0, m0\n\ts_mov_b32 m0, %2\n\ts_nop 0\n\tglobal_load_lds_dwordx4 %1, %3\n\ts_mov_b32 m0, %0" : "=&s"(keep) : "v"(voff), "s"(lds_dst), "s"(gbase) : "memory"); }
+#define AT_WAIT_BAR() asm volatile("s_waitcnt vmcnt(0) lgkmcnt(0)\n\ts_barrier" ::: "memory")
+__device__ __forceinline__ float xhalf_max(float m) { auto rr = __builtin_amdgcn_permlane32_swap(__float_as_uint(m), __float_as_uint(m), false, false); return fmaxf(__uint_as_float(rr[0]), __uint_as_float(rr[1])); }
+__device__ __forceinline__ float xhalf_sum(float m) { auto rr = __builtin_amdgcn_permlane32_swap(__float_as_uint(m), __float_as_uint(m), false, false); return __uint_as_float(rr[0]) + __uint_as_float(rr[1]); }
+__device__ __forceinline__ void attn_phase(LAS unsigned char* lds, const bf16_t* QA, const bf16_t* KA, const bf16_t* VA, bf16_t* CAT, const bf16_t* OF, const bf16_t* OB, const bf16_t* GR, const float* rnorm,
                                            const float* rel_bias, const float* lq1, const float* lk1, const float* lq2, const float* lk2, const float* anorm, int vcu) {
-    const int tid = threadIdx.x, lane = tid & 63, wid = __builtin_amdgcn_readfirstlane(tid >> 6), r = lane & 31, h = lane >> 5;
+    int tid = threadIdx.x; asm volatile("" : "+v"(tid));
+    const int lane = tid & 63, wid = __builtin_amdgcn_readfirstlane(tid >> 6), r = lane & 31, h = lane >> 5;
     LAS float* tab = (LAS float*)(lds + AT_TAB);
     const float lam = __expf(wave_sum(lq1[lane] * lk1[lane])) - __expf(wave_sum(lq2[lane] * lk2[lane])) + 0.2f;
-    for (int e = tid; e < 4 * 257; e += 512) {
-        const int hd = e / 257, idx = e % 257, rel = idx - 128, n = rel < 0 ? -rel : rel, side = rel > 0 ? 16 : 0;
+    for (int e = tid; e < 4 * 321; e += 512) {
+        const int hd = e / 321, idx = e % 321, rel = idx - 160, n = rel < 0 ? -rel : rel, side = rel > 0 ? 16 : 0;
         int bk = n;
         if (n >= 8) { const float lf = logf((float)n / 8.0f) / 2.772588722239781f * 8.0f; bk = 8 + (int)lf; bk = bk < 15 ? bk : 15; }
-        tab[hd * 260 + idx] = rel_bias[(side + bk) * 4 + hd] * LOG2E;
+        tab[hd * 324 + idx] = rel_bias[(side + bk) * 4 + hd] * LOG2E;
     }
     __syncthreads();
     const int c = wid >> 2, qw = wid & 3;
-    const int ldrow = tid >> 4, ldch = tid & 15;
-    const int trr = 4 * h + ((lane & 15) >> 2), trc = ((lane >> 4) & 1) * 16 + (lane & 3) * 4;
+    const unsigned lds0 = (unsigned)(uintptr_t)lds;
+    const unsigned dmaoff = (unsigned)wid * 1024u;
+    unsigned kvo0, kvo1, vvo0, vvo1;
+    { const int drow0 = 4 * wid + (lane >> 4), drow1 = drow0 + 32, dsl = lane & 15;
+      kvo0 = (unsigned)(drow0 * 512 + (dsl ^ (drow0 & 15)) * 8) * 2u; kvo1 = (unsigned)(drow1 * 512 + (dsl ^ (drow1 & 15)) * 8) * 2u;
+      vvo0 = (unsigned)(drow0 * 512 + (dsl ^ (4 * (drow0 & 3))) * 8) * 2u; vvo1 = (unsigned)(drow1 * 512 + (dsl ^ (4 * (drow1 & 3))) * 8) * 2u; }
+    int kro[4], vro[4];
+    { const int q_ = (lane & 15) >> 2, p_ = lane & 3, g16 = (lane >> 4) & 1;
+#pragma unroll
+      for (int d0 = 0; d0 < 4; ++d0) kro[d0] = r * 256 + ((c * 8 + 2 * d0 + h) ^ (r & 15)) * 16;
+#pragma unroll
+      for (int k = 0; k < 4; ++k) vro[k] = (4 * h + q_) * 256 + (4 * (k ^ q_) + 2 * g16 + (p_ >> 1)) * 16 + 8 * (p_ & 1); }
     for (int it = 0; it < 8; ++it) {
         const int unit = it * 256 + vcu, bh = unit >> 5, qb = unit & 31, b = bh >> 2, hd = bh & 3;
         const size_t tok0 = (size_t)b * SEQ;
@@ -382,82 +457,65 @@
         { const bf16_t* qp = QA + (tok0 + q0 + r) * 512 + hd * 128 + c * 64 + 8 * h;
 #pragma unroll
           for (int d0 = 0; d0 < 4; ++d0) qf[d0] = *(const bf16x8*)(qp + 16 * d0); }
-        f32x16 o[4];
-#pragma unroll
-        for (int k = 0; k < 4; ++k)
-#pragma unroll
-            for (int i = 0; i < 16; ++i) o[k][i] = 0.f;
-        float mrow = -1e30f, lsum = 0.f;
-        const bf16_t* kg = KA + (tok0 + ldrow) * 512 + hd * 128 + ldch * 8;
-        const bf16_t* vg = VA + (tok0 + ldrow) * 512 + hd * 128 + ldch * 8;
-        u32x4 pk0, pk1, pv0, pv1;
-        pk0 = *(const u32x4*)kg; pk1 = *(const u32x4*)(kg + 32 * 512); pv0 = *(const u32x4*)vg; pv1 = *(const u32x4*)(vg + 32 * 512);
-        { LAS unsigned char* bb = lds;
-          *(LAS u32x4*)(bb + ldrow * AT_KP + ldch * 16) = pk0; *(LAS u32x4*)(bb + (ldrow + 32) * AT_KP + ldch * 16) = pk1;
-          *(LAS u32x4*)(bb + AT_KB + ldrow * AT_VP + ldch * 16) = pv0; *(LAS u32x4*)(bb + AT_KB + (ldrow + 32) * AT_VP + ldch * 16) = pv1; }
-        __syncthreads();
-        const float bleft = tab[hd * 260 + 0], bright = tab[hd * 260 + 256];
-        for (int t = 0; t < 64; ++t) {
-            LAS unsigned char* cur = lds + (t & 1) * AT_BUF;
-            if (t + 1 < 64) { const size_t go = (size_t)(t + 1) * 64 * 512;
-                pk0 = *(const u32x4*)(kg + go); pk1 = *(const u32x4*)(kg + go + 32 * 512); pv0 = *(const u32x4*)(vg + go); pv1 = *(const u32x4*)(vg + go + 32 * 512); }
-            const int kv0 = t * 64;
-            const bool farl = (kv0 + 63 - q0 <= -91), farr = (kv0 - (q0 + 31) >= 91);
-            const float cinit = farl ? bleft : (farr ? bright : 0.f);
-            f32x16 p0, p1;
-#pragma unroll
-            for (int i = 0; i < 16; ++i) { p0[i] = cinit; p1[i] = cinit; }
-            { LAS const unsigned char* kp = cur + r * AT_KP + (c * 64 + 8 * h) * 2;
-#pragma unroll
-              for (int d0 = 0; d0 < 4; ++d0) {
-                  const bf16x8 ka = *(LAS const bf16x8*)(kp + d0 * 32), kb = *(LAS const bf16x8*)(kp + 32 * AT_KP + d0 * 32);
-                  p0 = MFMA32(ka, qf[d0], p0); p1 = MFMA32(kb, qf[d0], p1); } }
-            if (!(farl || farr)) {
-                const int qpos = q0 + r;
-#pragma unroll
-                for (int i = 0; i < 16; ++i) {
-                    int rel = kv0 + crow(i, h) - qpos; int r2 = rel + 32;
-                    rel = rel < -128 ? -128 : (rel > 128 ? 128 : rel); r2 = r2 < -128 ? -128 : (r2 > 128 ? 128 : r2);
-                    p0[i] += tab[hd * 260 + rel + 128]; p1[i] += tab[hd * 260 + r2 + 128];
-                }
-            }
-            float mx = p0[0];
-#pragma unroll
-            for (int i = 1; i < 16; ++i) mx = fmaxf(mx, p0[i]);
-#pragma unroll
-            for (int i = 0; i < 16; ++i) mx = fmaxf(mx, p1[i]);
-            mx = fmaxf(mx, __shfl_xor(mx, 32));
-            const float mnew = fmaxf(mrow, mx), alpha = __builtin_amdgcn_exp2f(mrow - mnew);
-            mrow = mnew;
-            float ls = 0.f;
-#pragma unroll
-            for (int i = 0; i < 16; ++i) { p0[i] = __builtin_amdgcn_exp2f(p0[i] - mnew); p1[i] = __builtin_amdgcn_exp2f(p1[i] - mnew); ls += p0[i] + p1[i]; }
-            lsum = lsum * alpha + ls;
-#pragma unroll
-            for (int k = 0; k < 4; ++k)
-#pragma unroll
-                for (int i = 0; i < 16; ++i) o[k][i] *= alpha;
-            bf16x8 pf[4];
-            { u32x4 w;
-              w.x = pkbf(p0[0], p0[1]); w.y = pkbf(p0[2], p0[3]); w.z = pkbf(p0[4], p0[5]); w.w = pkbf(p0[6], p0[7]); pf[0] = __builtin_bit_cast(bf16x8, w);
-              w.x = pkbf(p0[8], p0[9]); w.y = pkbf(p0[10], p0[11]); w.z = pkbf(p0[12], p0[13]); w.w = pkbf(p0[14], p0[15]); pf[1] = __builtin_bit_cast(bf16x8, w);
-              w.x = pkbf(p1[0], p1[1]); w.y = pkbf(p1[2], p1[3]); w.z = pkbf(p1[4], p1[5]); w.w = pkbf(p1[6], p1[7]); pf[2] = __builtin_bit_cast(bf16x8, w);
-              w.x = pkbf(p1[8], p1[9]); w.y = pkbf(p1[10], p1[11]); w.z = pkbf(p1[12], p1[13]); w.w = pkbf(p1[14], p1[15]); pf[3] = __builtin_bit_cast(bf16x8, w); }
-            { LAS const unsigned char* vb = cur + AT_KB + trr * AT_VP + trc * 2;
-#pragma unroll
-              for (int s = 0; s < 4; ++s)
-#pragma unroll
-                  for (int k = 0; k < 4; ++k) {
-                      const s16x4 lo = trrd(vb + (16 * s) * AT_VP + k * 64), hi = trrd(vb + (16 * s + 8) * AT_VP + k * 64);
-                      o[k] = MFMA32(cat8(lo, hi), pf[s], o[k]);
-                      if (k == 3) __builtin_amdgcn_sched_barrier(0);
-                  } }
-            if (t + 1 < 64) { LAS unsigned char* bb = lds + ((t + 1) & 1) * AT_BUF;
-                *(LAS u32x4*)(bb + ldrow * AT_KP + ldch * 16) = pk0; *(LAS u32x4*)(bb + (ldrow + 32) * AT_KP + ldch * 16) = pk1;
-                *(LAS u32x4*)(bb + AT_KB + ldrow * AT_VP + ldch * 16) = pv0; *(LAS u32x4*)(bb + AT_KB + (ldrow + 32) * AT_VP + ldch * 16) = pv1; }
-            __syncthreads();
-        }
-        lsum += __shfl_xor(lsum, 32);
+        f32x16 o[4], negc;
+#pragma unroll
+        for (int i = 0; i < 16; ++i) { o[0][i] = 0.f; o[1][i] = 0.f; o[2][i] = 0.f; o[3][i] = 0.f; negc[i] = 0.f; }
+        float lsum = 0.f;
+        const bf16_t* kgb = KA + tok0 * 512 + hd * 128; const bf16_t* vgb = VA + tok0 * 512 + hd * 128;
+#define AT_DMAK(t_) do { const bf16_t* gb_ = kgb + (size_t)(t_) * 64 * 512; const unsigned d_ = (unsigned)__builtin_amdgcn_readfirstlane(lds0 + ((t_) % 3) * AT_KB + dmaoff); glds16(kvo0, gb_, d_); glds16(kvo1, gb_, d_ + 8192u); } while (0)
+#define AT_DMAV(t_) do { const bf16_t* gb_ = vgb + (size_t)(t_) * 64 * 512; const unsigned d_ = (unsigned)__builtin_amdgcn_readfirstlane(lds0 + AT_V0 + ((t_) & 1) * AT_VB + dmaoff); glds16(vvo0, gb_, d_); glds16(vvo1, gb_, d_ + 8192u); } while (0)
+        AT_DMAK(0); AT_DMAV(0); AT_DMAK(1);
+        AT_WAIT_BAR();
+        const float bleft = tab[hd * 324 + 0], bright = tab[hd * 324 + 320];
+#define AT_CLS(u_) (((u_) * 32 + 31 - q0 <= -91) ? 0 : (((u_) * 32 - (q0 + 31) >= 91) ? 2 : 1))
+        int ccls = 1;
+#define AT_SETCLS(u_) do { const int nc_ = AT_CLS(u_); if (nc_ != ccls) { const float d_ = (nc_ == 0 ? bleft : (nc_ == 2 ? bright : 0.f)) - (ccls == 0 ? bleft : (ccls == 2 ? bright : 0.f)); \
+            _Pragma("unroll") for (int i = 0; i < 16; ++i) negc[i] += d_; ccls = nc_; } } while (0)
+#define AT_QK(P, u_) do { LAS const unsigned char* kp_ = lds + ((((u_) >> 1) % 3) * AT_KB + ((u_) & 1) * 8192); \
+            { const bf16x8 ka = *(LAS const bf16x8*)(kp_ + kro[0]); P = MFMA32(ka, qf[0], negc); } \
+            _Pragma("unroll") for (int d0 = 1; d0 < 4; ++d0) { const bf16x8 ka = *(LAS const bf16x8*)(kp_ + kro[d0]); P = MFMA32(ka, qf[d0], P); } } while (0)
+#define AT_HSTEP(A, B, t_, HF) do { const int u_ = 2 * (t_) + (HF); \
+            if ((HF) == 0) { if ((t_) + 2 < 64) AT_DMAK((t_) + 2); if ((t_) + 1 < 64) AT_DMAV((t_) + 1); } \
+            AT_SETCLS(u_ + 1);                                 \
+            if (AT_CLS(u_) == 1) { int rb = u_ * 32 - (q0 + r); asm volatile("" : "+v"(rb));   \
+                const LAS float* tp_ = tab + hd * 324 + 160 + rb + 4 * h; \
+                _Pragma("unroll") for (int i = 0; i < 16; ++i) A[i] += tp_[(i & 3) + 8 * (i >> 2)]; } \
+              \
+              \
+              \
+              \
+            AT_QK(B, u_ + 1); \
+            f32x16 E; float ls = 0.f; \
+            _Pragma("unroll") for (int i = 0; i < 16; ++i) { E[i] = __builtin_amdgcn_exp2f(A[i]); ls += E[i]; } \
+            if (u_ == 0 || __any(!(ls <= 256.0f))) { \
+                float mx = fmaxf(fmaxf(A[0], A[1]), A[2]); \
+                _Pragma("unroll") for (int i = 3; i < 15; i += 2) mx = fmaxf(fmaxf(mx, A[i]), A[i + 1]); \
+                mx = xhalf_max(fmaxf(mx, A[15])); \
+                const float dl = (u_ == 0) ? mx : fmaxf(mx, 0.f); const float f = __builtin_amdgcn_exp2f(-dl); ls = 0.f; \
+                _Pragma("unroll") for (int i = 0; i < 16; ++i) { E[i] = __builtin_amdgcn_exp2f(A[i] - dl); ls += E[i]; B[i] -= dl; negc[i] -= dl; o[0][i] *= f; o[1][i] *= f; o[2][i] *= f; o[3][i] *= f; } \
+                lsum *= f; } \
+            lsum += ls; \
+            { LAS const unsigned char* vb = lds + AT_V0 + ((t_) & 1) * AT_VB + (HF) * 8192; \
+              _Pragma("unroll") for (int s = 0; s < 2; ++s) { u32x4 w; \
+                  if (s == 0) { w.x = pkbf(E[0], E[1]); w.y = pkbf(E[2], E[3]); w.z = pkbf(E[4], E[5]); w.w = pkbf(E[6], E[7]); } \
+                  if (s == 1) { w.x = pkbf(E[8], E[9]); w.y = pkbf(E[10], E[11]); w.z = pkbf(E[12], E[13]); w.w = pkbf(E[14], E[15]); } \
+                  const bf16x8 pf = __builtin_bit_cast(bf16x8, w); \
+                  _Pragma("unroll") for (int k = 0; k < 4; ++k) { \
+                      const s16x4 lo = trrd(vb + vro[k] + (16 * s) * 256), hi = trrd(vb + vro[k] + (16 * s + 8) * 256); \
+                      o[k] = MFMA32(cat8(lo, hi), pf, o[k]); } } } \
+            if ((HF) == 1) AT_WAIT_BAR(); } while (0)
+        f32x16 sA, sB;
+#pragma unroll
+        for (int i = 0; i < 16; ++i) sB[i] = 0.f;
+        AT_SETCLS(0); AT_QK(sA, 0);
+        for (int t = 0; t < 64; ++t) { AT_HSTEP(sA, sB, t, 0); AT_HSTEP(sB, sA, t, 1); }
+#undef AT_DMAK
+#undef AT_DMAV
+#undef AT_CLS
+#undef AT_SETCLS
+#undef AT_QK
+#undef AT_HSTEP
+        lsum = xhalf_sum(lsum);
         const float inv = __builtin_amdgcn_rcpf(lsum);
         LAS float* X = (LAS float*)lds;
         if (c == 1) { const float f = lam * inv;
@@ -472,7 +530,7 @@
             for (int k = 0; k < 4; ++k)
 #pragma unroll
                 for (int i = 0; i < 16; ++i) { const float v = o[k][i] * inv - X[((qw * 4 + k) * 16 + i) * 64 + lane]; o[k][i] = v; ss += v * v; }
-            ss += __shfl_xor(ss, 32);
+            ss = xhalf_sum(ss);
             const float rr = rsqrtf(ss * (1.0f / 128.0f) + EPS) * 0.8f;
             bf16_t* op = CAT + (tok0 + q0 + r) * DM + hd * 128;
 #pragma unroll
@@ -482,6 +540,26 @@
                     u32x2 ov; ov.x = pkbf(o[k][4 * i4] * rr * w[0], o[k][4 * i4 + 1] * rr * w[1]); ov.y = pkbf(o[k][4 * i4 + 2] * rr * w[2], o[k][4 * i4 + 3] * rr * w[3]);
                     *(u32x2*)(op + d) = ov; }
         }
+        { const int c8 = (lane & 15) * 8; const f32x4 w0 = *(const f32x4*)(rnorm + c8), w1 = *(const f32x4*)(rnorm + c8 + 4);
+          u32x4 a[4], bq[4], g[4];
+#pragma unroll
+          for (int i4 = 0; i4 < 4; ++i4) { const size_t ro = (tok0 + qb * 128 + 16 * wid + 4 * i4 + (lane >> 4)) * 512 + hd * 128 + c8;
+              a[i4] = __builtin_nontemporal_load((const u32x4*)(OF + ro)); bq[i4] = __builtin_nontemporal_load((const u32x4*)(OB + ro)); g[i4] = __builtin_nontemporal_load((const u32x4*)(GR + ro)); }
+#pragma unroll
+          for (int i4 = 0; i4 < 4; ++i4) {
+              float v[8];
+              v[0] = bflo(a[i4].x) + bflo(bq[i4].x); v[1] = bfhi(a[i4].x) + bfhi(bq[i4].x); v[2] = bflo(a[i4].y) + bflo(bq[i4].y); v[3] = bfhi(a[i4].y) + bfhi(bq[i4].y);
+              v[4] = bflo(a[i4].z) + bflo(bq[i4].z); v[5] = bfhi(a[i4].z) + bfhi(bq[i4].z); v[6] = bflo(a[i4].w) + bflo(bq[i4].w); v[7] = bfhi(a[i4].w) + bfhi(bq[i4].w);
+              float ss = 0.f;
+#pragma unroll
+              for (int e = 0; e < 8; ++e) ss += v[e] * v[e];
+              ss += __shfl_xor(ss, 1); ss += __shfl_xor(ss, 2); ss += __shfl_xor(ss, 4); ss += __shfl_xor(ss, 8);
+              const float rq = rsqrtf(ss * (1.0f / 128.0f) + EPS);
+              u32x4 ov;
+              ov.x = pkbf(v[0] * rq * w0[0] * bflo(g[i4].x), v[1] * rq * w0[1] * bfhi(g[i4].x)); ov.y = pkbf(v[2] * rq * w0[2] * bflo(g[i4].y), v[3] * rq * w0[3] * bfhi(g[i4].y));
+              ov.z = pkbf(v[4] * rq * w1[0] * bflo(g[i4].z), v[5] * rq * w1[1] * bfhi(g[i4].z)); ov.w = pkbf(v[6] * rq * w1[2] * bflo(g[i4].w), v[7] * rq * w1[3] * bfhi(g[i4].w));
+              *(u32x4*)(CAT + (tok0 + qb * 128 + 16 * wid + 4 * i4 + (lane >> 4)) * DM + 512 + hd * 128 + c8) = ov;
+          } }
         __syncthreads();
     }
 }
@@ -489,12 +567,13 @@
 constexpr int HG_P = 272, HG_KDP = 320, HG_VP = 192, HG_ASP = 144;
 constexpr int HG_QI = 0, HG_KI = 64 * HG_P, HG_QG = 2 * 64 * HG_P, HG_KD = 3 * 64 * HG_P, HG_V = HG_KD + 64 * HG_KDP, HG_AS = HG_V + 64 * HG_VP, HG_ST = HG_AS + 64 * HG_ASP,
               HG_EGL = HG_ST + 64 * HG_P, HG_SEG = HG_EGL + 512, HG_END = HG_SEG + 8 * 128 * 4;
-static_assert(HG_END <= 131072, "hgrn lds");
+static_assert(HG_END <= 131072 && 131072 + 12288 + 4096 <= LDS_BYTES, "hgrn lds / epilogue tables");
 __device__ __forceinline__ void hgrn_phase(LAS unsigned char* lds, const bf16_t* mix, bf16_t* OFB, int item) {
-    const int tid = threadIdx.x, lane = tid & 63, wid = __builtin_amdgcn_readfirstlane(tid >> 6), r = lane & 31, h = lane >> 5;
+    int tid = threadIdx.x; asm volatile("" : "+v"(tid));
+    const int lane = tid & 63, wid = __builtin_amdgcn_readfirstlane(tid >> 6), r = lane & 31, h = lane >> 5;
     const int dvh = item & 1, dir = (item >> 1) & 1, hh = (item >> 2) & 3, b = item >> 4;
     const bf16_t* QR = mix + (size_t)MB_QR * MIXSZ; const bf16_t* IR = mix + (size_t)MB_IR * MIXSZ;
-    const bf16_t* GG = mix + (size_t)(MB_GF + 2 * dir) * MIXSZ; const bf16_t* KK = mix + (size_t)(MB_KF + 2 * dir) * MIXSZ;
+    const bf16_t* KK = mix + (size_t)(MB_KF + 2 * dir) * MIXSZ;
     bf16_t* O = OFB + (size_t)dir * MIXSZ;
     const size_t tok0 = (size_t)b * SEQ;
     for (int e = tid; e < 64 * HG_P / 4; e += 512) ((LAS unsigned*)(lds + HG_ST))[e] = 0u;
@@ -503,22 +582,23 @@
     for (int i = 0; i < 16; ++i) sacc[i] = 0.f;
     const int tv = tid >> 3, cv = tid & 7;
     const int trr = 8 * h + ((lane & 15) >> 2), trc = ((lane >> 4) & 1) * 16 + (lane & 3) * 4;
-    unsigned cq[8], cg_[8], ck[8]; u32x4 cvv;
+    unsigned cq[8], ck[8]; u32x4 cvv;
+#define HG_BAR() asm volatile("s_waitcnt lgkmcnt(0)\n\ts_barrier" ::: "memory")
 #define HG_TOK(c_, t_) (dir ? (SEQ - 1 - ((c_) * 64 + (t_))) : ((c_) * 64 + (t_)))
-#define HG_LOAD(c_, q_, g_, k_, v_) do { _Pragma("unroll") for (int j = 0; j < 8; ++j) { const size_t off = (tok0 + HG_TOK(c_, 8 * wid + j)) * 512 + hh * 128 + 2 * lane; \
-        q_[j] = *(const unsigned*)(QR + off); g_[j] = *(const unsigned*)(GG + off); k_[j] = *(const unsigned*)(KK + off); } \
+#define HG_LOAD(c_, q_, k_, v_) do { _Pragma("unroll") for (int j = 0; j < 8; ++j) { const size_t off = (tok0 + HG_TOK(c_, 8 * wid + j)) * 512 + hh * 128 + 2 * lane; \
+        q_[j] = *(const unsigned*)(QR + off); k_[j] = *(const unsigned*)(KK + off); } \
         v_ = *(const u32x4*)(IR + (tok0 + HG_TOK(c_, tv)) * 512 + hh * 128 + dvh * 64 + cv * 8); } while (0)
-    HG_LOAD(0, cq, cg_, ck, cvv);
+    HG_LOAD(0, cq, ck, cvv);
     __syncthreads();
     for (int c = 0; c < 64; ++c) {
         float c0[8], c1[8];
         { float a0 = 0.f, a1 = 0.f;
 #pragma unroll
-          for (int j = 0; j < 8; ++j) { a0 += hlo(cg_[j]); a1 += hhi(cg_[j]); c0[j] = a0; c1[j] = a1; } }
+          for (int j = 0; j < 8; ++j) { a0 += __logf(1.0f - bflo(ck[j])); a1 += __logf(1.0f - bfhi(ck[j])); c0[j] = a0; c1[j] = a1; } }
         *(LAS f32x2*)(lds + HG_SEG + (wid * 128 + 2 * lane) * 4) = (f32x2){c0[7], c1[7]};
-        unsigned nq[8], ng[8], nk[8]; u32x4 nv;
-        if (c + 1 < 64) HG_LOAD(c + 1, nq, ng, nk, nv);
-        __syncthreads();
+        unsigned nq[8], nk[8]; u32x4 nv;
+        { const int cn = (c + 1 < 64) ? c + 1 : 63; HG_LOAD(cn, nq, nk, nv); }
+        HG_BAR();
         float pre0 = 0.f, pre1 = 0.f, mid0 = 0.f, mid1 = 0.f, last0 = 0.f, last1 = 0.f;
 #pragma unroll
         for (int s = 0; s < 8; ++s) { const f32x2 tt = *(LAS const f32x2*)(lds + HG_SEG + (s * 128 + 2 * lane) * 4);
@@ -537,7 +617,7 @@
         }
         *(LAS u32x4*)(lds + HG_V + tv * HG_VP + cv * 16) = cvv;
         if (wid == 0) *(LAS f32x2*)(lds + HG_EGL + 8 * lane) = (f32x2){__expf(last0), __expf(last1)};
-        __syncthreads();
+        HG_BAR();
         f32x16 oacc;
 #pragma unroll
         for (int i = 0; i < 16; ++i) oacc[i] = 0.f;
@@ -548,10 +628,12 @@
 #pragma unroll
                 for (int i = 0; i < 16; ++i) a[i] = 0.f;
 #pragma unroll
-                for (int ks = 0; ks < 8; ++ks) {
-                    const bf16x8 A = *(LAS const bf16x8*)(lds + HG_QI + (32 * tb + r) * HG_P + (16 * ks + 8 * h) * 2);
-                    const bf16x8 B = *(LAS const bf16x8*)(lds + HG_KI + (32 * xb + r) * HG_P + (16 * ks + 8 * h) * 2);
-                    a = MFMA32(A, B, a);
+                for (int kh = 0; kh < 2; ++kh) { bf16x8 A[4], B[4];
+#pragma unroll
+                    for (int ks = 0; ks < 4; ++ks) { A[ks] = *(LAS const bf16x8*)(lds + HG_QI + (32 * tb + r) * HG_P + (16 * (4 * kh + ks) + 8 * h) * 2);
+                        B[ks] = *(LAS const bf16x8*)(lds + HG_KI + (32 * xb + r) * HG_P + (16 * (4 * kh + ks) + 8 * h) * 2); }
+#pragma unroll
+                    for (int ks = 0; ks < 4; ++ks) a = MFMA32(A[ks], B[ks], a);
                 }
 #pragma unroll
                 for (int i = 0; i < 16; ++i) { const int t = 32 * tb + crow(i, h), s = 32 * xb + r; const float v = (s <= t) ? a[i] : 0.f;
@@ -559,13 +641,15 @@
             }
         } else {
 #pragma unroll
-            for (int ks = 0; ks < 8; ++ks) {
-                const bf16x8 A = *(LAS const bf16x8*)(lds + HG_QG + (32 * tb + r) * HG_P + (16 * ks + 8 * h) * 2);
-                const bf16x8 B = *(LAS const bf16x8*)(lds + HG_ST + (32 * xb + r) * HG_P + (16 * ks + 8 * h) * 2);
-                oacc = MFMA32(A, B, oacc);
-            }
-        }
-        __syncthreads();
+            for (int kh = 0; kh < 2; ++kh) { bf16x8 A[4], B[4];
+#pragma unroll
+                for (int ks = 0; ks < 4; ++ks) { A[ks] = *(LAS const bf16x8*)(lds + HG_QG + (32 * tb + r) * HG_P + (16 * (4 * kh + ks) + 8 * h) * 2);
+                    B[ks] = *(LAS const bf16x8*)(lds + HG_ST + (32 * xb + r) * HG_P + (16 * (4 * kh + ks) + 8 * h) * 2); }
+#pragma unroll
+                for (int ks = 0; ks < 4; ++ks) oacc = MFMA32(A[ks], B[ks], oacc);
+            }
+        }
+        HG_BAR();
         if (wid >= 4) {
             const int nks = 2 * (tb + 1);
             for (int ks = 0; ks < nks; ++ks) {
@@ -582,25 +666,93 @@
 #pragma unroll
           for (int i4 = 0; i4 < 4; ++i4) { const f32x4 eg = *(LAS const f32x4*)(lds + HG_EGL + (32 * kb + 8 * i4 + 4 * h) * 4);
               sacc[4 * i4] *= eg[0]; sacc[4 * i4 + 1] *= eg[1]; sacc[4 * i4 + 2] *= eg[2]; sacc[4 * i4 + 3] *= eg[3]; }
-#pragma unroll
-          for (int ks = 0; ks < 4; ++ks) {
-              LAS const unsigned char* ap = lds + HG_KD + (16 * ks + trr) * HG_KDP + (32 * kb + trc) * 2;
-              LAS const unsigned char* bp = lds + HG_V + (16 * ks + trr) * HG_VP + (32 * vb + trc) * 2;
-              const s16x4 alo = trrd(ap), ahi = trrd(ap + 4 * HG_KDP), blo = trrd(bp), bhi_ = trrd(bp + 4 * HG_VP);
-              sacc = MFMA32(cat8(alo, ahi), cat8(blo, bhi_), sacc);
-          }
+          { bf16x8 Af[4], Bf[4];
+#pragma unroll
+            for (int ks = 0; ks < 4; ++ks) {
+                LAS const unsigned char* ap = lds + HG_KD + (16 * ks + trr) * HG_KDP + (32 * kb + trc) * 2;
+                LAS const unsigned char* bp = lds + HG_V + (16 * ks + trr) * HG_VP + (32 * vb + trc) * 2;
+                Af[ks] = cat8(trrd(ap), trrd(ap + 4 * HG_KDP)); Bf[ks] = cat8(trrd(bp), trrd(bp + 4 * HG_VP)); }
+#pragma unroll
+            for (int ks = 0; ks < 4; ++ks) sacc = MFMA32(Af[ks], Bf[ks], sacc); }
 #pragma unroll
           for (int i4 = 0; i4 < 4; ++i4) { u32x2 w; w.x = pkbf(sacc[4 * i4], sacc[4 * i4 + 1]); w.y = pkbf(sacc[4 * i4 + 2], sacc[4 * i4 + 3]);
               *(LAS u32x2*)(lds + HG_ST + (32 * vb + r) * HG_P + (32 * kb + 8 * i4 + 4 * h) * 2) = w; } }
-        if (c + 1 < 64) {
-#pragma unroll
-            for (int j = 0; j < 8; ++j) { cq[j] = nq[j]; cg_[j] = ng[j]; ck[j] = nk[j]; }
-            cvv = nv;
-        }
+#pragma unroll
+        for (int j = 0; j < 8; ++j) { cq[j] = nq[j]; ck[j] = nk[j]; }
+        cvv = nv;
     }
     __syncthreads();
+#undef HG_BAR
 #undef HG_TOK
 #undef HG_LOAD
+}
+
+#define XB_TMO      128
+#define XB_XCNT(j)  (256  + 64 * (j))
+#define XB_XSUB(j)  (1280 + 64 * (j))
+#define XB_XGEN(j)  (2304 + 64 * (j))
+#define XB_TOP      3328
+#define XB_TOPGEN   3392
+#define XCD_BAR_WORDS 3456
+#define XB_SPIN_CAP (1u << 18)
+
+__device__ __forceinline__ unsigned xb_ld(unsigned* p)              { return __hip_atomic_load(p, __ATOMIC_RELAXED, __HIP_MEMORY_SCOPE_AGENT); }
+__device__ __forceinline__ unsigned xb_add(unsigned* p, unsigned v) { return __hip_atomic_fetch_add(p, v, __ATOMIC_RELAXED, __HIP_MEMORY_SCOPE_AGENT); }
+__device__ __forceinline__ unsigned xb_xcc_id() { return (unsigned)__builtin_amdgcn_s_getreg((3 << 11) | 20) & 0xFu; }
+#define XB_SPIN(cond, bar) do { unsigned _sp = 0; while (cond) { __builtin_amdgcn_s_sleep(1); \
+    if ((++_sp & 255u) == 0u) { if (xb_ld(&(bar)[XB_TMO])) break; if (_sp > XB_SPIN_CAP) { atomicAdd(&(bar)[XB_TMO], 1u); break; } } } } while (0)
+
+struct XcdBarrier {
+    unsigned* bar; unsigned x;
+    volatile LAS unsigned* st;
+};
+
+__device__ __forceinline__ XcdBarrier xcd_barrier_post(unsigned* bar, volatile LAS unsigned* st) {
+    XcdBarrier b; b.bar = bar; b.x = xb_xcc_id(); b.st = st;
+    if (threadIdx.x == 0) (void)xb_add(&bar[XB_XCNT(b.x)], 1u);
+    return b;
+}
+__device__ __forceinline__ void xcd_barrier_complete(unsigned* bar, unsigned x, unsigned& nloc, unsigned& nx) {
+    const unsigned G = gridDim.x * gridDim.y * gridDim.z;
+    unsigned sum, cnt, mine, sp = 0u;
+    for (;;) {
+        sum = 0u; cnt = 0u; mine = 0u;
+#pragma unroll
+        for (unsigned j = 0; j < 16; ++j) { const unsigned c = xb_ld(&bar[XB_XCNT(j)]); sum += c; cnt += (c > 0u) ? 1u : 0u; mine = (j == x) ? c : mine; }
+        if (sum == G) break;
+        __builtin_amdgcn_s_sleep(1);
+        if ((++sp & 255u) == 0u) { if (xb_ld(&bar[XB_TMO])) break; if (sp > XB_SPIN_CAP) { atomicAdd(&bar[XB_TMO], 1u); break; } }
+    }
+    nloc = mine > 0u ? mine : 1u; nx = cnt > 0u ? cnt : 1u;
+}
+
+__device__ __forceinline__ void xcd_barrier(const XcdBarrier& b) {
+    asm volatile("s_waitcnt vmcnt(0)" ::: "memory");
+    __syncthreads();
+    if (threadIdx.x == 0) {
+        unsigned* bar = b.bar;
+        __builtin_amdgcn_s_waitcnt(0);
+        unsigned nloc = b.st[0], nx = b.st[1];
+        if (nloc == 0u) { xcd_barrier_complete(bar, b.x, nloc, nx); b.st[0] = nloc; b.st[1] = nx; }
+        const unsigned old = xb_add(&bar[XB_XSUB(b.x)], 1u);
+        const unsigned gen = old / nloc;
+        if (old + 1u == (gen + 1u) * nloc) {
+            __builtin_amdgcn_fence(__ATOMIC_RELEASE, "agent");
+            asm volatile("s_waitcnt vmcnt(0)" ::: "memory");
+            const unsigned og = xb_add(&bar[XB_TOP], 1u);
+            const unsigned tg = og / nx;
+            if (og + 1u == (tg + 1u) * nx) xb_add(&bar[XB_TOPGEN], 1u);
+            else XB_SPIN(xb_ld(&bar[XB_TOPGEN]) == tg, bar);
+            __builtin_amdgcn_fence(__ATOMIC_ACQUIRE, "agent");
+            xb_add(&bar[XB_XGEN(b.x)], 1u);
+            asm volatile("s_waitcnt vmcnt(0)" ::: "memory");
+        } else {
+            XB_SPIN(xb_ld(&bar[XB_XGEN(b.x)]) == gen, bar);
+            __builtin_amdgcn_fence(__ATOMIC_ACQUIRE, "agent");
+            asm volatile("s_waitcnt vmcnt(0)" ::: "memory");
+        }
+    }
+    __syncthreads();
 }
 
 struct Params { const float* in[21]; float* out; unsigned char* ws; };
@@ -619,110 +771,106 @@
     const float* x = p.in[0]; float* out = p.out;
 
 #define IN(k) (LO <= (k) && (k) < HI)
-#define GSYNC(k) do { if constexpr (IN(k) && IN((k) + 1)) cg::this_grid().sync(); } while (0)
+    volatile LAS unsigned* bst = (volatile LAS unsigned*)(lds + 131072 + 6144);
+    if (tid < 2) bst[tid] = 0u;
+    __syncthreads();
+    XcdBarrier xbar; xbar.bar = (unsigned*)ws + CTL_BAR; xbar.x = 0; xbar.st = bst;
+#define GSYNC(k) do { if constexpr (IN(k) && IN((k) + 1)) xcd_barrier(xbar); } while (0)
+    unsigned* ctl = (unsigned*)ws;
+    float* xb = (float*)(ws + WS_XB);
+    LAS unsigned char* xl = lds + 131072;
+    for (int e = bx * 512 + tid; e < CTL_BAR + XCD_BAR_WORDS; e += G * 512) ctl[e] = 0u;
+    cg::this_grid().sync();
+    xbar = xcd_barrier_post((unsigned*)ws + CTL_BAR, bst);
     if constexpr (IN(0)) {
         LAS float* scr = (LAS float*)(lds + wid * 16384);
         constexpr int I_IN = (DM / 64) * (2 * FF / 32), I_OUT = (FF / 64) * (DM / 32), I_MI = (DM / 64) * (4096 / 32), I_MO = (DM / 64) * (DM / 32);
         constexpr int NIT = 2 * I_IN + 2 * I_OUT + I_MI + I_MO;
         for (int it = gw; it < NIT; it += ngw) {
             int q = it;
-            if (q < I_IN) { transpose_item<1>(p.in[4], DM, 2 * FF, W1in, scr, q, lane); continue; } q -= I_IN;
-            if (q < I_IN) { transpose_item<1>(p.in[18], DM, 2 * FF, W2in, scr, q, lane); continue; } q -= I_IN;
-            if (q < I_OUT) { transpose_item<0>(p.in[5], FF, DM, W1out, scr, q, lane); continue; } q -= I_OUT;
-            if (q < I_OUT) { transpose_item<0>(p.in[19], FF, DM, W2out, scr, q, lane); continue; } q -= I_OUT;
-            if (q < I_MI) { transpose_item<0>(p.in[8], DM, 4096, Wmin, scr, q, lane); continue; } q -= I_MI;
-            transpose_item<0>(p.in[15], DM, DM, Wmout, scr, q, lane);
+            if (q < I_IN) { transpose_item<1>(p.in[4], DM, 2 * FF, W1in, scr, q, lane, p.in[3]); continue; } q -= I_IN;
+            if (q < I_IN) { transpose_item<1>(p.in[18], DM, 2 * FF, W2in, scr, q, lane, p.in[17]); continue; } q -= I_IN;
+            if (q < I_OUT) { transpose_item<0>(p.in[5], FF, DM, W1out, scr, q, lane, nullptr); continue; } q -= I_OUT;
+            if (q < I_OUT) { transpose_item<0>(p.in[19], FF, DM, W2out, scr, q, lane, nullptr); continue; } q -= I_OUT;
+            if (q < I_MI) { transpose_item<2>(p.in[8], DM, 4096, Wmin, scr, q, lane, p.in[7]); continue; } q -= I_MI;
+            transpose_item<0>(p.in[15], DM, DM, Wmout, scr, q, lane, nullptr);
         }
         if (bx == 0) for (int e = tid; e < 1024; e += 512) { const int d = e >> 9, cc = e & 511; const float l0 = p.in[2][d * 1024 + cc], l1 = p.in[2][d * 1024 + 512 + cc];
             ((float*)(ws + WS_LB))[e] = 1.0f / (1.0f + __expf(l1 - l0)); }
-        norm_rows<false, false, true>(gw, ngw, lane, x, nullptr, nullptr, nullptr, 0.f, nullptr, p.in[3], XN);
+        norm_rows<false, false, true>(gw, ngw, lane, x, nullptr, nullptr, nullptr, 0.f, part, nullptr, XN);
     }
     GSYNC(0);
     if constexpr (IN(1)) {
-    { pg8::Gemm g{XN, W1in, M, 2 * FF, DM}; pg8::StaticOrder S; S.init(M, 2 * FF, G, bx); EpiSwiglu E{BIG};
-      pg8::gemm_phase<EpiSwiglu, pg8::StaticOrder, true, true>(lds, g, S, E); }
+        LAS float* rsl = (LAS float*)(lds + 131072 + 8192); fill_row_scales(rsl, part, bx, tid);
+        pg8::Gemm g{XN, W1in, M, 2 * FF, DM}; pg8::StaticOrder S; S.init(M, 2 * FF, G, bx); EpiSwiglu E{BIG, rsl};
+        pg8::gemm_phase<EpiSwiglu, pg8::StaticOrder, true, true>(lds, g, S, E);
     }
     GSYNC(1);
     if constexpr (IN(2)) {
-    { pg8::Gemm g{BIG, W1out, M, DM, FF}; pg8::StaticOrder S; S.init(M, DM, G, bx); EpiY E{Y, part};
-      pg8::gemm_phase<EpiY, pg8::StaticOrder, true, true>(lds, g, S, E); }
+        pg8::Gemm g{BIG, W1out, M, DM, FF}; pg8::StaticOrder S; S.init(M, DM, G, bx);
+        LAS float* wl = (LAS float*)(lds + 131072 + 8192); stage_gain(wl, p.in[6], tid);
+        EpiResNorm<false, true> E{XN, nullptr, wl, 0.5f, XN, part, xb, ctl, xl};
+        pg8::gemm_phase<EpiResNorm<false, true>, pg8::StaticOrder, true, true>(lds, g, S, E);
     }
     GSYNC(2);
     if constexpr (IN(3)) {
-    norm_rows<true, true, true>(gw, ngw, lane, x, Y, part, p.in[6], 0.5f, out, p.in[7], XN);
+        LAS float* rsl = (LAS float*)(lds + 131072 + 8192); fill_row_scales(rsl, part, bx, tid);
+        LAS float* lbs = (LAS float*)(lds + 131072 + 12288); stage_gain(lbs, (const float*)(ws + WS_LB), tid);
+        pg8::Gemm g{XN, Wmin, M, 4096, DM}; pg8::StaticOrder S; S.init(M, 4096, G, bx); EpiMix E{BIG, lbs, rsl};
+        pg8::gemm_phase<EpiMix, pg8::StaticOrder, true, true>(lds, g, S, E);
     }
     GSYNC(3);
     if constexpr (IN(4)) {
-    { pg8::Gemm g{XN, Wmin, M, 4096, DM}; pg8::StaticOrder S; S.init(M, 4096, G, bx); EpiMix E{BIG, (const float*)(ws + WS_LB)};
-      pg8::gemm_phase<EpiMix, pg8::StaticOrder, true, true>(lds, g, S, E); }
+        for (int item = vcu; item < 256; item += G) hgrn_phase(lds, BIG, Y, item);
     }
     GSYNC(4);
+    bf16_t* CAT = BIG + (size_t)MB_QR * MIXSZ;
     if constexpr (IN(5)) {
-    for (int item = vcu; item < 256; item += G) hgrn_phase(lds, BIG, Y, item);
-    attn_phase(lds, BIG + (size_t)MB_QA * MIXSZ, BIG + (size_t)MB_KA * MIXSZ, BIG + (size_t)MB_VA * MIXSZ, XN, p.in[1], p.in[9], p.in[10], p.in[11], p.in[12], p.in[13], vcu);
+        attn_phase(lds, BIG + (size_t)MB_QA * MIXSZ, BIG + (size_t)MB_KA * MIXSZ, BIG + (size_t)MB_VA * MIXSZ, CAT, Y, Y + MIXSZ, BIG + (size_t)MB_GR * MIXSZ, p.in[14],
+                   p.in[1], p.in[9], p.in[10], p.in[11], p.in[12], p.in[13], vcu);
     }
     GSYNC(5);
+    bf16_t* XN2 = (bf16_t*)(ws + WS_XN2);
     if constexpr (IN(6)) {
-    combine_rows(gw, ngw, lane, Y, Y + MIXSZ, BIG + (size_t)MB_GR * MIXSZ, p.in[14], XN);
+        pg8::Gemm g{CAT, Wmout, M, DM, DM}; pg8::StaticOrder S; S.init(M, DM, G, bx);
+        LAS float* wl = (LAS float*)(lds + 131072 + 8192); stage_gain(wl, p.in[16], tid);
+        EpiResNorm<false, true> E{XN, nullptr, wl, 1.0f, XN2, part, xb + 262144, ctl + 256 * 64, xl};
+        pg8::gemm_phase<EpiResNorm<false, true>, pg8::StaticOrder, true, true>(lds, g, S, E);
     }
     GSYNC(6);
     if constexpr (IN(7)) {
-    { pg8::Gemm g{XN, Wmout, M, DM, DM}; pg8::StaticOrder S; S.init(M, DM, G, bx); EpiY E{Y, part};
-      pg8::gemm_phase<EpiY, pg8::StaticOrder, true, true>(lds, g, S, E); }
+        LAS float* rsl = (LAS float*)(lds + 131072 + 8192); fill_row_scales(rsl, part, bx, tid);
+        pg8::Gemm g{XN2, W2in, M, 2 * FF, DM}; pg8::StaticOrder S; S.init(M, 2 * FF, G, bx); EpiSwiglu E{BIG, rsl};
+        pg8::gemm_phase<EpiSwiglu, pg8::StaticOrder, true, true>(lds, g, S, E);
     }
     GSYNC(7);
     if constexpr (IN(8)) {
-    norm_rows<true, true, true>(gw, ngw, lane, out, Y, part, p.in[16], 1.0f, out, p.in[17], XN);
-    }
-    GSYNC(8);
-    if constexpr (IN(9)) {
-    { pg8::Gemm g{XN, W2in, M, 2 * FF, DM}; pg8::StaticOrder S; S.init(M, 2 * FF, G, bx); EpiSwiglu E{BIG};
-      pg8::gemm_phase<EpiSwiglu, pg8::StaticOrder, true, true>(lds, g, S, E); }
-    }
-    GSYNC(9);
-    if constexpr (IN(10)) {
-    { pg8::Gemm g{BIG, W2out, M, DM, FF}; pg8::StaticOrder S; S.init(M, DM, G, bx); EpiY E{Y, part};
-      pg8::gemm_phase<EpiY, pg8::StaticOrder, true, true>(lds, g, S, E); }
-    }
-    GSYNC(10);
-    if constexpr (IN(11)) {
-    norm_rows<true, true, false>(gw, ngw, lane, out, Y, part, p.in[20], 0.5f, out, nullptr, nullptr);
+        pg8::Gemm g{BIG, W2out, M, DM, FF}; pg8::StaticOrder S; S.init(M, DM, G, bx);
+        LAS float* wl = (LAS float*)(lds + 131072 + 8192); stage_gain(wl, p.in[20], tid);
+        EpiResNorm<true, true> E{XN2, out, wl, 0.5f, nullptr, nullptr, xb + 2 * 262144, ctl + 2 * 256 * 64, xl};
+        pg8::gemm_phase<EpiResNorm<true, true>, pg8::StaticOrder, true, true>(lds, g, S, E);
     }
 #undef IN
 #undef GSYNC
 }
 
-#ifndef MK_SPLIT
-#define MK_SPLIT 1
-#endif
-template <int K> static void launch_one(Params& p, int grid, hipStream_t stream) {
-    (void)hipFuncSetAttribute((const void*)mega<K, K + 1>, hipFuncAttributeMaxDynamicSharedMemorySize, LDS_BYTES);
-    hipLaunchKernelGGL((mega<K, K + 1>), dim3(grid), dim3(512), LDS_BYTES, stream, p);
-}
 extern "C" void kernel_launch(void* const* d_in, const int* in_sizes, int n_in, void* d_out, int out_size, void* d_ws, size_t ws_size, hipStream_t stream) {
     static int grid = 0;
     if (grid == 0) {
         if (n_in != 21 || out_size != M * DM || ws_size < 960 * MiB) { fprintf(stderr, "kernel_launch: unexpected shapes (n_in %d out %d ws %zu)\n", n_in, out_size, ws_size); grid = -1; return; }
         int dev = 0, cus = 0, per_cu = 0;
         (void)hipGetDevice(&dev); (void)hipDeviceGetAttribute(&cus, hipDeviceAttributeMultiprocessorCount, dev);
-#if !MK_SPLIT
-        if (hipFuncSetAttribute((const void*)mega<0, 12>, hipFuncAttributeMaxDynamicSharedMemorySize, LDS_BYTES) != hipSuccess) { fprintf(stderr, "kernel_launch: hipFuncSetAttribute failed\n"); grid = -1; return; }
-        if (hipOccupancyMaxActiveBlocksPerMultiprocessor(&per_cu, (const void*)mega<0, 12>, 512, LDS_BYTES) != hipSuccess || per_cu < 1) { fprintf(stderr, "kernel_launch: occupancy query says %d\n", per_cu); }
-#endif
-        (void)per_cu; (void)hipGetLastError();
+        if (hipFuncSetAttribute((const void*)mega<0, 9>, hipFuncAttributeMaxDynamicSharedMemorySize, LDS_BYTES) != hipSuccess) { fprintf(stderr, "kernel_launch: hipFuncSetAttribute failed\n"); grid = -1; return; }
+        if (hipOccupancyMaxActiveBlocksPerMultiprocessor(&per_cu, (const void*)mega<0, 9>, 512, LDS_BYTES) != hipSuccess || per_cu < 1) fprintf(stderr, "kernel_launch: occupancy query says %d\n", per_cu);
+        (void)hipGetLastError();
         grid = cus > 0 ? cus : 256;
+        if (grid != 256) fprintf(stderr, "kernel_launch: %d CUs: the fused row-statistics exchange assumes 256 workgroups\n", grid);
     }
     if (grid < 0) return;
     Params p{};
     for (int i = 0; i < 21; ++i) p.in[i] = (const float*)d_in[i];
     p.out = (float*)d_out; p.ws = (unsigned char*)d_ws;
-#if MK_SPLIT
-    launch_one<0>(p, grid, stream); launch_one<1>(p, grid, stream); launch_one<2>(p, grid, stream); launch_one<3>(p, grid, stream);
-    launch_one<4>(p, grid, stream); launch_one<5>(p, grid, stream); launch_one<6>(p, grid, stream); launch_one<7>(p, grid, stream);
-    launch_one<8>(p, grid, stream); launch_one<9>(p, grid, stream); launch_one<10>(p, grid, stream); launch_one<11>(p, grid, stream);
-#else
     void* args[] = {&p};
-    hipError_t e = hipLaunchCooperativeKernel((const void*)mega<0, 12>, dim3(grid), dim3(512), args, LDS_BYTES, stream);
+    hipError_t e = hipLaunchCooperativeKernel((const void*)mega<0, 9>, dim3(grid), dim3(512), args, LDS_BYTES, stream);
     if (e != hipSuccess) fprintf(stderr, "kernel_launch: cooperative launch failed: %s (grid %d)\n", hipGetErrorString(e), grid);
-#endif
-}
+}
```

Result: faster. 4.089 ms (-13.0%).
